# Kernel optimization log

Hardware: AMD Instinct MI355X
Metric: run time of the kernel (lower is better)

## Reference

```python
"""One inference step of a 4-layer hybrid decoder trunk (interleaved multi-scale pooling / GLA
mixers, squared-ReLU MLP, DeepNorm post-LayerNorm), run for a prompt group and a sample group
that share the same weights.

Inputs:
  x_prompt  (BATCH, SEQ, D_MODEL)            new sequences, positions 0..SEQ-1
  x_sample  (DEC_BATCH, DEC_SEQ, D_MODEL)    new tokens at positions PAST_LEN..PAST_LEN+DEC_SEQ-1
  state_pool (N_POOL_LAYERS, DEC_BATCH, POOL_CTX, D_MODEL)  last 15 input rows of each pooling layer
  state_gla  (N_GLA_LAYERS, DEC_BATCH, GLA_HEADS, GLA_DK, GLA_DV)  GLA recurrent state per layer/head
  weights (see setup_inputs)
Outputs (tuple):
  y_prompt          (BATCH, SEQ, D_MODEL)
  y_sample          (DEC_BATCH, DEC_SEQ, D_MODEL)
  new_pool_prompt   (N_POOL_LAYERS, BATCH, POOL_CTX, D_MODEL)
  new_gla_prompt    (N_GLA_LAYERS, BATCH, GLA_HEADS, GLA_DK, GLA_DV)
  new_pool_sample   (N_POOL_LAYERS, DEC_BATCH, POOL_CTX, D_MODEL)
  new_gla_sample    (N_GLA_LAYERS, DEC_BATCH, GLA_HEADS, GLA_DK, GLA_DV)
Layer i uses mixer (i mod 2): 0 = causal multi-scale pooling, 1 = gated linear attention.
Each layer: x <- LN(alpha*x + mixer(x)); x <- LN(alpha*x + mlp(x)).
"""
import jax, jax.numpy as jnp
from jax import lax

D_MODEL = 2048
BATCH = 4
SEQ = 2048
DEPTH = 4
DEC_BATCH = 128
DEC_SEQ = 1
PAST_LEN = 16384

N_MIXERS = 2
POOL_WINDOWS = (2, 4, 8, 16)
N_POOL_GROUPS = len(POOL_WINDOWS)
POOL_GROUP = D_MODEL // N_POOL_GROUPS
POOL_CTX = max(POOL_WINDOWS) - 1
GLA_HEADS = 4
GLA_KEY_DIM = D_MODEL // 2
GLA_VAL_DIM = D_MODEL
GLA_DK = GLA_KEY_DIM // GLA_HEADS
GLA_DV = GLA_VAL_DIM // GLA_HEADS
GLA_GATE_RANK = 16
GLA_GATE_TEMP = 16.0
GLA_CHUNK = 16
GLA_IN = 2 * GLA_KEY_DIM + 2 * GLA_VAL_DIM + GLA_GATE_RANK
D_FF = 4 * D_MODEL
LN_EPS = 1e-5
RMS_EPS = 1e-5
DN_ALPHA = (2 * DEPTH) ** 0.25
DN_BETA = (8 * DEPTH) ** -0.25
N_POOL_LAYERS = (DEPTH + 1) // 2
N_GLA_LAYERS = DEPTH // 2


def layer_norm(x, g, b):
    xf = x.astype(jnp.float32)
    mu = jnp.mean(xf, axis=-1, keepdims=True)
    var = jnp.mean(jnp.square(xf - mu), axis=-1, keepdims=True)
    y = (xf - mu) * lax.rsqrt(var + LN_EPS) * g.astype(jnp.float32) + b.astype(jnp.float32)
    return y.astype(x.dtype)


def pool_mixer(x_ctx, x, pos0, w_groups, scale):
    """Causal multi-scale pooling: per channel group, trailing mean over w positions minus the token.
    x_ctx: (B, n_ctx, D) earlier rows (absolute position of x_ctx[:,0] is pos0); x: (B, L, D).
    Returns mixer output (B, L, D) and the last POOL_CTX rows of [x_ctx; x]."""
    n_ctx = x_ctx.shape[1]
    L = x.shape[1]
    xe = jnp.concatenate([x_ctx, x.astype(x_ctx.dtype)], axis=1)
    cs = jnp.cumsum(xe.astype(jnp.float32), axis=1)
    pos = pos0 + n_ctx + jnp.arange(L, dtype=jnp.int32)
    xf = x.astype(jnp.float32)
    outs = []
    for g, w in enumerate(POOL_WINDOWS):
        sl = slice(g * POOL_GROUP, (g + 1) * POOL_GROUP)
        csp = jnp.pad(cs[..., sl], ((0, 0), (w, 0), (0, 0)))
        win = csp[:, n_ctx + w:] - csp[:, n_ctx:n_ctx + L]
        count = jnp.minimum(pos + 1, w).astype(jnp.float32)[None, :, None]
        p = win / count - xf[..., sl]
        outs.append(jnp.einsum('blc,cd->bld', p, w_groups[g].astype(jnp.float32)))
    y = jnp.concatenate(outs, axis=-1) * scale.astype(jnp.float32)
    new_state = xe[:, -POOL_CTX:]
    return y.astype(x.dtype), new_state


def gla_mixer(x, s0, w_in, w_gate_up, gate_bias, norm_w, w_out):
    """Gated linear attention, per-token recurrence S_t = diag(a_t) S_{t-1} + k_t^T v_t, o_t = q_t S_t,
    evaluated in chunks of GLA_CHUNK with exact per-token causality. s0: (B, H, DK, DV)."""
    B, L, _ = x.shape
    K, V = GLA_KEY_DIM, GLA_VAL_DIM
    proj = jnp.einsum('bld,de->ble', x, w_in)
    q, k, v, og, gk_low = jnp.split(proj, [K, 2 * K, 2 * K + V, 2 * K + 2 * V], axis=-1)
    gk = jnp.einsum('blr,rk->blk', gk_low, w_gate_up) + gate_bias
    log_a = jax.nn.log_sigmoid(gk.astype(jnp.float32)) / GLA_GATE_TEMP
    q = q.astype(jnp.float32).reshape(B, L, GLA_HEADS, GLA_DK) * (GLA_DK ** -0.5)
    k = k.astype(jnp.float32).reshape(B, L, GLA_HEADS, GLA_DK)
    v = v.astype(jnp.float32).reshape(B, L, GLA_HEADS, GLA_DV)
    log_a = log_a.reshape(B, L, GLA_HEADS, GLA_DK)
    C = min(GLA_CHUNK, L)
    n_chunks = -(-L // C)
    pad = n_chunks * C - L

    def to_chunks(t):
        t = jnp.pad(t, ((0, 0), (0, pad), (0, 0), (0, 0)))
        t = t.reshape(B, n_chunks, C, GLA_HEADS, t.shape[-1])
        return jnp.transpose(t, (1, 0, 3, 2, 4))

    mask = jnp.tril(jnp.ones((C, C), dtype=bool))[:, :, None]

    def step(S, inp):
        qc, kc, vc, lac = inp
        bcum = jnp.cumsum(lac, axis=2)
        diff = bcum[:, :, :, None, :] - bcum[:, :, None, :, :]
        decay = jnp.exp(jnp.where(mask, diff, -jnp.inf))
        attn = jnp.einsum('bhik,bhjk,bhijk->bhij', qc, kc, decay)
        o = jnp.einsum('bhij,bhjv->bhiv', attn, vc) + \
            jnp.einsum('bhik,bhkv->bhiv', qc * jnp.exp(bcum), S)
        b_last = bcum[:, :, -1:, :]
        S_new = S * jnp.exp(b_last[:, :, 0, :, None]) + \
            jnp.einsum('bhjk,bhjv->bhkv', kc * jnp.exp(b_last - bcum), vc)
        return S_new, o

    S_final, o = lax.scan(step, s0.astype(jnp.float32),
                          (to_chunks(q), to_chunks(k), to_chunks(v), to_chunks(log_a)))
    o = jnp.transpose(o, (1, 0, 3, 2, 4)).reshape(B, n_chunks * C, GLA_HEADS, GLA_DV)[:, :L]
    o = o * lax.rsqrt(jnp.mean(jnp.square(o), axis=-1, keepdims=True) + RMS_EPS) * norm_w.astype(jnp.float32)
    o = o.reshape(B, L, V) * jax.nn.silu(og.astype(jnp.float32))
    y = jnp.einsum('blv,vd->bld', o.astype(x.dtype), w_out)
    return y, S_final.astype(x.dtype)


def sq_relu_mlp(x, w1, b1, w2, b2):
    h = jnp.square(jax.nn.relu(jnp.einsum('bld,df->blf', x, w1) + b1))
    return jnp.einsum('blf,fd->bld', h, w2) + b2


def trunk(x, pool_ctx, gla_init, pos0, pool_w, pool_scale, gla_w_in, gla_w_gate_up, gla_gate_bias,
          gla_norm_w, gla_w_out, ln_mix_g, ln_mix_b, mlp_w1, mlp_b1, mlp_w2, mlp_b2, ln_ffn_g, ln_ffn_b):
    pool_states, gla_states = [], []
    for i in range(DEPTH):
        j = i // N_MIXERS
        if i % N_MIXERS == 0:
            ctx = x[:, :0] if pool_ctx is None else pool_ctx[j]
            h, st = pool_mixer(ctx, x, pos0, pool_w[j], pool_scale[j])
            pool_states.append(st)
        else:
            s0 = (jnp.zeros((x.shape[0], GLA_HEADS, GLA_DK, GLA_DV), jnp.float32)
                  if gla_init is None else gla_init[j])
            h, st = gla_mixer(x, s0, gla_w_in[j], gla_w_gate_up[j], gla_gate_bias[j],
                              gla_norm_w[j], gla_w_out[j])
            gla_states.append(st)
        x = layer_norm(DN_ALPHA * x + h, ln_mix_g[i], ln_mix_b[i])
        x = layer_norm(DN_ALPHA * x + sq_relu_mlp(x, mlp_w1[i], mlp_b1[i], mlp_w2[i], mlp_b2[i]),
                       ln_ffn_g[i], ln_ffn_b[i])
    return x, jnp.stack(pool_states), jnp.stack(gla_states)


def setup_inputs(seed: int = 0) -> dict:
    key = jax.random.key(seed)
    ks = jax.random.split(key, 24)
    f32 = jnp.float32
    nrm = lambda k, shape, s: jax.random.normal(k, shape, f32) * s
    return {
        "x_prompt": nrm(ks[0], (BATCH, SEQ, D_MODEL), 1.0),
        "x_sample": nrm(ks[1], (DEC_BATCH, DEC_SEQ, D_MODEL), 1.0),
        "state_pool": nrm(ks[2], (N_POOL_LAYERS, DEC_BATCH, POOL_CTX, D_MODEL), 1.0),
        "state_gla": nrm(ks[3], (N_GLA_LAYERS, DEC_BATCH, GLA_HEADS, GLA_DK, GLA_DV), 0.5),
        "pool_w": nrm(ks[4], (N_POOL_LAYERS, N_POOL_GROUPS, POOL_GROUP, POOL_GROUP), POOL_GROUP ** -0.5 * DN_BETA),
        "pool_scale": 1.0 + nrm(ks[5], (N_POOL_LAYERS, D_MODEL), 0.1),
        "gla_w_in": nrm(ks[6], (N_GLA_LAYERS, D_MODEL, GLA_IN), D_MODEL ** -0.5),
        "gla_w_gate_up": nrm(ks[7], (N_GLA_LAYERS, GLA_GATE_RANK, GLA_KEY_DIM), GLA_GATE_RANK ** -0.5),
        "gla_gate_bias": nrm(ks[8], (N_GLA_LAYERS, GLA_KEY_DIM), 0.1),
        "gla_norm_w": 1.0 + nrm(ks[9], (N_GLA_LAYERS, GLA_DV), 0.1),
        "gla_w_out": nrm(ks[10], (N_GLA_LAYERS, GLA_VAL_DIM, D_MODEL), GLA_VAL_DIM ** -0.5 * DN_BETA),
        "ln_mix_g": 1.0 + nrm(ks[11], (DEPTH, D_MODEL), 0.1),
        "ln_mix_b": nrm(ks[12], (DEPTH, D_MODEL), 0.02),
        "mlp_w1": nrm(ks[13], (DEPTH, D_MODEL, D_FF), D_MODEL ** -0.5),
        "mlp_b1": nrm(ks[14], (DEPTH, D_FF), 0.02),
        "mlp_w2": nrm(ks[15], (DEPTH, D_FF, D_MODEL), D_FF ** -0.5 * DN_BETA),
        "mlp_b2": nrm(ks[16], (DEPTH, D_MODEL), 0.02),
        "ln_ffn_g": 1.0 + nrm(ks[17], (DEPTH, D_MODEL), 0.1),
        "ln_ffn_b": nrm(ks[18], (DEPTH, D_MODEL), 0.02),
    }


def reference(x_prompt, x_sample, state_pool, state_gla, pool_w, pool_scale, gla_w_in, gla_w_gate_up,
              gla_gate_bias, gla_norm_w, gla_w_out, ln_mix_g, ln_mix_b, mlp_w1, mlp_b1, mlp_w2, mlp_b2,
              ln_ffn_g, ln_ffn_b):
    y_prompt, new_pool_prompt, new_gla_prompt = trunk(
        x_prompt, None, None, 0, pool_w, pool_scale, gla_w_in, gla_w_gate_up, gla_gate_bias,
        gla_norm_w, gla_w_out, ln_mix_g, ln_mix_b, mlp_w1, mlp_b1, mlp_w2, mlp_b2, ln_ffn_g, ln_ffn_b)
    y_sample, new_pool_sample, new_gla_sample = trunk(
        x_sample, state_pool, state_gla, PAST_LEN - POOL_CTX, pool_w, pool_scale, gla_w_in,
        gla_w_gate_up, gla_gate_bias, gla_norm_w, gla_w_out, ln_mix_g, ln_mix_b, mlp_w1, mlp_b1,
        mlp_w2, mlp_b2, ln_ffn_g, ln_ffn_b)
    return (y_prompt, y_sample, new_pool_prompt, new_gla_prompt, new_pool_sample, new_gla_sample)
```

## Files before the change

### kernel.hip

```cpp
#include <hip/hip_runtime.h>
#include <cstdio>
#include <cstdint>

#ifndef MK_N_LAUNCHES
#define MK_N_LAUNCHES 1
#endif

#define RP_PRO 1
#define RP_POOL 1
#define RP_MLP 1
#define RP_GLAGEMM 1
#define RP_GLAMIX 1
#define RP_MICRO 1
#define RP_DEC 1
#define GAS __attribute__((address_space(1)))
#define LAS __attribute__((address_space(3)))
typedef unsigned short bf16;
typedef unsigned v4u __attribute__((ext_vector_type(4)));
typedef unsigned v2u __attribute__((ext_vector_type(2)));
typedef float f32x4 __attribute__((ext_vector_type(4)));
typedef float f32x16 __attribute__((ext_vector_type(16)));
typedef short bf16x8 __attribute__((ext_vector_type(8)));

constexpr int D = 2048, MP = 8192, MS = 128, MT = 8320, DFF = 8192, SEQ = 2048, NBAT = 4, NH = 4, DK = 256, DV = 512, KD = 1024;
constexpr int GIN = 6160, NRANK = 16, CH = 64, NCH = 32, PCTX = 15;
constexpr float ALPHA = 1.6817928305074290f;
constexpr float LN_EPS = 1e-5f, RMS_EPS = 1e-5f;
constexpr int NPHASE = 31;
constexpr int NWAVES = 8;

constexpr size_t O_YP = 0, O_YS = 16777216, O_PP = 17039360, O_GP = 17285120, O_PS = 21479424, O_GS = 29343744, O_END = 163561472;

constexpr size_t MiB = 1u << 20;
constexpr size_t WS_CTL = 0, CTL_ZERO_BYTES = 1 * MiB;
constexpr size_t WS_WP = 1 * MiB, WS_WIN = 5 * MiB, WS_WOUT = 54 * MiB, WS_W1 = 70 * MiB, WS_W2 = 198 * MiB;
constexpr size_t WS_X32 = 326 * MiB, WS_XB = 391 * MiB, WS_Y32 = 424 * MiB, WS_PB = 488 * MiB, WS_OB = 521 * MiB, WS_HB = 554 * MiB;
constexpr size_t WS_QK = 684 * MiB, WS_OG = 716 * MiB, WS_VT = 748 * MiB, WS_QT = 780 * MiB, WS_KT = 812 * MiB, WS_ST = 828 * MiB;
constexpr size_t WS_DEC = 956 * MiB, WS_GKL = 957 * MiB, WS_SQKV = 958 * MiB, WS_SLAB = 961 * MiB, WS_PAR = 965 * MiB, WS_WSUM = 966 * MiB, WS_END = 968 * MiB;
constexpr int PAR_PSCALE = 0, PAR_WGU = 4096, PAR_GBIAS = 36864, PAR_NORMW = 38912, PAR_LNMG = 39936, PAR_LNMB = 48128, PAR_B1 = 56320, PAR_B2 = 89088, PAR_LNFG = 97280, PAR_LNFB = 105472, PAR_END = 113664;
constexpr size_t WIN_LAYER = (size_t)GIN * D;
constexpr int CW_BAR = 4096;

constexpr int LDS_BYTES = 147456;
constexpr int MISC_OFF = 147200;

__device__ __forceinline__ unsigned cvt_pk_bf16(float lo, float hi) { unsigned r; asm volatile("v_cvt_pk_bf16_f32 %0, %1, %2" : "=v"(r) : "v"(lo), "v"(hi)); return r; }
__device__ __forceinline__ float bf2f(unsigned short b) { return __uint_as_float(((unsigned)b) << 16); }
__device__ __forceinline__ float wave_sum(float v) {
#pragma unroll
    for (int o = 1; o < 64; o <<= 1) v += __shfl_xor(v, o);
    return v;
}
__device__ __forceinline__ float logsigmoidf(float x) { return fminf(x, 0.f) - log1pf(expf(-fabsf(x))); }
__device__ __forceinline__ int fresh_tid() { int t = threadIdx.x; asm volatile("" : "+v"(t)); return t; }
#define LDS_WAIT() asm volatile("s_waitcnt lgkmcnt(0)" ::: "memory")
#define VM_WAIT() asm volatile("s_waitcnt vmcnt(0)" ::: "memory")

namespace pg8 {
#define PG8_LAS __attribute__((address_space(3)))
typedef unsigned short bf16_t;
typedef unsigned u32x4 __attribute__((ext_vector_type(4)));
constexpr int BM = 256, BK = 64, HALF = 128, HTB = HALF * BK * 2, STAGE_BYTES = 8 * HTB, NXCD = 8, WGM = 8;

__host__ __device__ __forceinline__ int lds_byte(int r, int c) { const int st = (r >> 4) * 2 + (c >> 5), rr = r & 15, cc = c & 31, ob = rr * 64 + cc * 2; return st * 1024 + (ob ^ (((ob >> 9) & 1) << 5)); }
__host__ __device__ __forceinline__ void stage_rc(int b, int& R, int& C) { const int st = b / 1024, sb = b % 1024, swz = sb ^ (((sb >> 9) & 1) << 5); R = (st >> 1) * 16 + swz / 64; C = (st & 1) * 32 + (swz % 64) / 2; }
__host__ __device__ __forceinline__ int perm32(int rho) { const int n = rho >> 4, i = rho & 15; return 8 * (i >> 2) + 4 * n + (i & 3); }

struct Unit { int pm, pn; };
struct Gemm { const bf16_t* A; const bf16_t* Bt; int lda, ldb, K, a_shift, a_step; };

struct StaticOrder {
    int nM, nN, nwg, G, c;
    __host__ __device__ void init(int M, int N, int G_, int c_) { nM = M / BM; nN = N / BM; nwg = nM * nN; G = G_; c = c_; }
    __host__ __device__ bool next(int i, Unit& u) const {
        const long L = (long)i * G + c; if (L >= nwg) return false;
        int wgid = (int)L; { const int q = nwg / NXCD, r = nwg % NXCD, xcd = wgid % NXCD, off = wgid / NXCD; wgid = (xcd < r ? xcd * (q + 1) : r * (q + 1) + (xcd - r) * q) + off; }
        const int nig = WGM * nN, gid = wgid / nig, fm = gid * WGM, gsz = (nM - fm) < WGM ? (nM - fm) : WGM;
        u.pm = fm + ((wgid % nig) % gsz); u.pn = (wgid % nig) / gsz; return true;
    }
    __device__ __forceinline__ void a_ready(const Unit&) const {}
    __device__ __forceinline__ void done(const Unit&) const {}
};

struct EpiF32 {
    static constexpr bool PERM = false, AFTER_DRAIN = false;
    float* C; int ldc;
    __device__ __forceinline__ void operator()(const f32x4 (&acc)[2][2][4][2], const Unit& u, int wr, int wc, int fr, int fq) const {
        const int row0 = u.pm * BM + wr * 64 + fr, col0 = u.pn * BM + wc * 32 + 4 * fq;
#pragma unroll
        for (int ai = 0; ai < 2; ++ai)
#pragma unroll
            for (int m = 0; m < 4; ++m) { float* rowp = C + (size_t)(row0 + ai * HALF + m * 16) * ldc + col0;
#pragma unroll
                for (int bj = 0; bj < 2; ++bj)
#pragma unroll
                    for (int n = 0; n < 2; ++n) *(f32x4*)(rowp + bj * HALF + n * 16) = acc[ai][bj][m][n]; }
    }
};
template <int ACT  > struct EpiBf16 {
    static constexpr bool PERM = true, AFTER_DRAIN = false;
    bf16_t* O; int ldc; const float* bias; int split_cols; size_t split_stride;
    __device__ __forceinline__ void operator()(const f32x4 (&acc)[2][2][4][2], const Unit& u, int wr, int wc, int fr, int fq) const {
        const int row0 = u.pm * BM + wr * 64 + fr; int colt = u.pn * BM; bf16_t* base = O;
        if (split_cols) { const int t = colt / split_cols; base += (size_t)t * split_stride; colt -= t * split_cols; }
        const int col0 = colt + wc * 32 + 8 * fq, bcol0 = u.pn * BM + wc * 32 + 8 * fq;
        f32x4 bv[2][2];
#pragma unroll
        for (int bj = 0; bj < 2; ++bj)
#pragma unroll
            for (int n = 0; n < 2; ++n) bv[bj][n] = bias ? *(const f32x4*)(bias + bcol0 + bj * HALF + 4 * n) : (f32x4){0.f, 0.f, 0.f, 0.f};
#pragma unroll
        for (int ai = 0; ai < 2; ++ai)
#pragma unroll
            for (int m = 0; m < 4; ++m) { bf16_t* rowp = base + (size_t)(row0 + ai * HALF + m * 16) * ldc + col0;
#pragma unroll
                for (int bj = 0; bj < 2; ++bj) { f32x4 v0 = acc[ai][bj][m][0] + bv[bj][0], v1 = acc[ai][bj][m][1] + bv[bj][1];
                    if (ACT == 1) {
#pragma unroll
                        for (int j = 0; j < 4; ++j) { const float a = fmaxf(v0[j], 0.f), b = fmaxf(v1[j], 0.f); v0[j] = a * a; v1[j] = b * b; } }
                    u32x4 w; w.x = cvt_pk_bf16(v0[0], v0[1]); w.y = cvt_pk_bf16(v0[2], v0[3]); w.z = cvt_pk_bf16(v1[0], v1[1]); w.w = cvt_pk_bf16(v1[2], v1[3]);
                    *(u32x4*)(rowp + bj * HALF) = w; } }
    }
};

template <class Epi, class Sched, bool ALIGN_EPI = false>
__device__ __forceinline__ void gemm_phase(PG8_LAS unsigned char* lds, const Gemm g, const Sched& S, const Epi& E) {
    const int tid = fresh_tid(), wid = __builtin_amdgcn_readfirstlane(tid >> 6), lane = tid & 63, wr = wid >> 2, wc = wid & 3, fr = lane & 15, fq = lane >> 4;
    const int K = g.K, nt = K / BK;
    unsigned voffA[2], voffB[2];
#pragma unroll
    for (int i = 0; i < 2; ++i) { int R, C; stage_rc(tid * 16 + i * 8192, R, C); const int Rb = Epi::PERM ? ((R & ~31) + perm32(R & 31)) : R;
        voffA[i] = (unsigned)(R * g.lda + C) * 2u; voffB[i] = (unsigned)(Rb * g.ldb + C) * 2u; }
    const size_t kstep = (size_t)(BK * 2);
    const size_t hstepA = (size_t)HALF * g.lda * 2, hstepB = (size_t)HALF * g.ldb * 2;
    const size_t tstepA = 2 * hstepA, tstepB = 2 * hstepB;
    const unsigned ldsw = (unsigned)wid * 1024u;
    const int aoff = lds_byte(wr * 64 + fr, fq * 8), boff = lds_byte(wc * 32 + fr, fq * 8);
#define PG8_SA(b, h) (((b) * 2 + (h)) * HTB)
#define PG8_SB(b, h) ((4 + (b) * 2 + (h)) * HTB)
#define PG8_STAGE(bufoff, gbase, voff) do { _Pragma("unroll") for (int _i = 0; _i < 2; ++_i) \
        __builtin_amdgcn_global_load_lds((const unsigned*)((const char*)(gbase) + (voff)[_i]), (PG8_LAS unsigned*)(lds + (bufoff) + ldsw + _i * 8192), 16, 0, 0); } while (0)
#define PG8_LDA(dst, b, h) do { _Pragma("unroll") for (int m = 0; m < 4; ++m) _Pragma("unroll") for (int k = 0; k < 2; ++k) dst[m][k] = *(const PG8_LAS bf16x8*)(lds + PG8_SA(b, h) + aoff + m * 2048 + k * 1024); } while (0)
#define PG8_LDB(dst, b, h) do { _Pragma("unroll") for (int n = 0; n < 2; ++n) _Pragma("unroll") for (int k = 0; k < 2; ++k) dst[n][k] = *(const PG8_LAS bf16x8*)(lds + PG8_SB(b, h) + boff + n * 2048 + k * 1024); } while (0)
#define PG8_MMA(ai, bj, At, Bt) do { __builtin_amdgcn_s_setprio(1); _Pragma("unroll") for (int m = 0; m < 4; ++m) _Pragma("unroll") for (int n = 0; n < 2; ++n) _Pragma("unroll") for (int k = 0; k < 2; ++k) \
        acc[ai][bj][m][n] = __builtin_amdgcn_mfma_f32_16x16x32_bf16(Bt[n][k], At[m][k], acc[ai][bj][m][n], 0, 0, 0); __builtin_amdgcn_s_setprio(0); } while (0)
#define PG8_WAIT_V(n) asm volatile("s_waitcnt vmcnt(" #n ")" ::: "memory")
#define PG8_WAIT_L(n) asm volatile("s_waitcnt lgkmcnt(" #n ")" ::: "memory")
#define PG8_BAR __builtin_amdgcn_s_barrier()
#define PG8_SCHED __builtin_amdgcn_sched_barrier(0)
#define PG8_APTR(u) ((const char*)g.A + (size_t)(u).pm * tstepA + (size_t)((u).pn >> g.a_shift) * (size_t)g.a_step)
#define PG8_BPTR(u) ((const char*)g.Bt + (size_t)(u).pn * tstepB)
    Unit cur, nxt; int ui = 0;
    if (!S.next(0, cur)) return;
    f32x4 acc[2][2][4][2];
#pragma unroll
    for (int a = 0; a < 2; ++a)
#pragma unroll
        for (int b = 0; b < 2; ++b)
#pragma unroll
            for (int m = 0; m < 4; ++m)
#pragma unroll
                for (int n = 0; n < 2; ++n) acc[a][b][m][n] = (f32x4){0.f, 0.f, 0.f, 0.f};
    bf16x8 At[4][2], B0[2][2], B1[2][2];
    const char* cA = PG8_APTR(cur); const char* cB = PG8_BPTR(cur);
    S.a_ready(cur);
    PG8_STAGE(PG8_SB(0, 0), cB, voffB); PG8_STAGE(PG8_SB(0, 1), cB + hstepB, voffB); PG8_STAGE(PG8_SA(0, 0), cA, voffA); PG8_STAGE(PG8_SA(0, 1), cA + hstepA, voffA);
    if (wr == 1) PG8_BAR;
    PG8_WAIT_V(2); PG8_BAR;
    PG8_STAGE(PG8_SB(1, 0), cB + kstep, voffB); PG8_STAGE(PG8_SA(1, 0), cA + kstep, voffA); PG8_STAGE(PG8_SB(1, 1), cB + hstepB + kstep, voffB);
    PG8_WAIT_V(6); PG8_BAR;
    for (;;) {
        const bool has_next = S.next(ui + 1, nxt);
        const char* nA = has_next ? PG8_APTR(nxt) : cA; const char* nB = has_next ? PG8_BPTR(nxt) : cB;
        for (int t = 0; t < nt; t += 2) {
            const bool last = (t == nt - 2);
            const char* a1 = cA + (size_t)(t + 1) * kstep;
            const char* a2 = last ? nA : cA + (size_t)(t + 2) * kstep; const char* b2 = last ? nB : cB + (size_t)(t + 2) * kstep;
            const char* a3 = a2 + kstep; const char* b3 = b2 + kstep;
            if (last && has_next) S.a_ready(nxt);
            PG8_LDB(B0, 0, 0); PG8_LDB(B1, 0, 1); PG8_SCHED; PG8_LDA(At, 0, 0); PG8_STAGE(PG8_SA(1, 1), a1 + hstepA, voffA);
            PG8_WAIT_V(8); PG8_WAIT_L(0); PG8_BAR; PG8_MMA(0, 0, At, B0); PG8_MMA(0, 1, At, B1); PG8_BAR; PG8_SCHED;
            PG8_LDA(At, 0, 1); PG8_STAGE(PG8_SB(0, 0), b2, voffB); PG8_STAGE(PG8_SB(0, 1), b2 + hstepB, voffB); PG8_STAGE(PG8_SA(0, 0), a2, voffA);
            PG8_WAIT_V(8); PG8_WAIT_L(0); PG8_BAR; PG8_MMA(1, 0, At, B0); PG8_MMA(1, 1, At, B1); PG8_BAR; PG8_SCHED;
            PG8_LDB(B0, 1, 0); PG8_LDB(B1, 1, 1); PG8_SCHED; PG8_LDA(At, 1, 0); PG8_STAGE(PG8_SA(0, 1), a2 + hstepA, voffA);
            PG8_WAIT_V(8); PG8_WAIT_L(0); PG8_BAR; PG8_MMA(0, 0, At, B0); PG8_MMA(0, 1, At, B1); PG8_BAR; PG8_SCHED;
            PG8_LDA(At, 1, 1); PG8_STAGE(PG8_SB(1, 0), b3, voffB); PG8_STAGE(PG8_SB(1, 1), b3 + hstepB, voffB); PG8_STAGE(PG8_SA(1, 0), a3, voffA);
            PG8_WAIT_V(8); PG8_WAIT_L(0); PG8_BAR; PG8_MMA(1, 0, At, B0); PG8_MMA(1, 1, At, B1); PG8_BAR; PG8_SCHED;
        }
        if constexpr (ALIGN_EPI) { if (wr == 0) PG8_BAR; }
        E(acc, cur, wr, wc, fr, fq); S.done(cur);
        if (!has_next) break;
#pragma unroll
        for (int a = 0; a < 2; ++a)
#pragma unroll
            for (int b = 0; b < 2; ++b)
#pragma unroll
                for (int m = 0; m < 4; ++m)
#pragma unroll
                    for (int n = 0; n < 2; ++n) acc[a][b][m][n] = (f32x4){0.f, 0.f, 0.f, 0.f};
        cur = nxt; cA = nA; cB = nB; ++ui;
        if constexpr (ALIGN_EPI) { if (wr == 1) PG8_BAR; }
    }
    PG8_WAIT_V(0);
    if constexpr (!ALIGN_EPI) { if (wr == 0) PG8_BAR; }
    PG8_BAR;
#undef PG8_SA
#undef PG8_SB
#undef PG8_STAGE
#undef PG8_LDA
#undef PG8_LDB
#undef PG8_MMA
#undef PG8_WAIT_V
#undef PG8_WAIT_L
#undef PG8_BAR
#undef PG8_SCHED
#undef PG8_APTR
#undef PG8_BPTR
}
}

#define XB_TMO      128
#define XB_XCNT(j)  (256  + 64 * (j))
#define XB_XSUB(j)  (1280 + 64 * (j))
#define XB_XGEN(j)  (2304 + 64 * (j))
#define XB_TOP      3328
#define XB_TOPGEN   3392
#define XCD_BAR_WORDS 3456
#define XB_SPIN_CAP (1u << 18)

__device__ __forceinline__ unsigned xb_ld(unsigned* p)              { return __hip_atomic_load(p, __ATOMIC_RELAXED, __HIP_MEMORY_SCOPE_AGENT); }
__device__ __forceinline__ unsigned xb_add(unsigned* p, unsigned v) { return __hip_atomic_fetch_add(p, v, __ATOMIC_RELAXED, __HIP_MEMORY_SCOPE_AGENT); }
__device__ __forceinline__ unsigned xb_xcc_id() { return (unsigned)__builtin_amdgcn_s_getreg((3 << 11) | 20) & 0xFu; }
#define XB_SPIN(cond, bar) do { unsigned _sp = 0; while (cond) { __builtin_amdgcn_s_sleep(1); \
    if ((++_sp & 255u) == 0u) { if (xb_ld(&(bar)[XB_TMO])) break; if (_sp > XB_SPIN_CAP) { atomicAdd(&(bar)[XB_TMO], 1u); break; } } } } while (0)

struct XcdBarrier { unsigned* bar; unsigned x; volatile LAS unsigned* st; };

__device__ __forceinline__ XcdBarrier xcd_barrier_post(unsigned* bar, volatile LAS unsigned* st) {
    XcdBarrier b; b.bar = bar; b.x = xb_xcc_id(); b.st = st;
    if (threadIdx.x == 0) (void)xb_add(&bar[XB_XCNT(b.x)], 1u);
    return b;
}
__device__ __forceinline__ void xcd_barrier_complete(unsigned* bar, unsigned x, unsigned& nloc, unsigned& nx) {
    const unsigned G = gridDim.x * gridDim.y * gridDim.z;
    unsigned sum, cnt, mine, sp = 0u;
    for (;;) {
        sum = 0u; cnt = 0u; mine = 0u;
#pragma unroll
        for (unsigned j = 0; j < 16; ++j) { const unsigned c = xb_ld(&bar[XB_XCNT(j)]); sum += c; cnt += (c > 0u) ? 1u : 0u; mine = (j == x) ? c : mine; }
        if (sum == G) break;
        __builtin_amdgcn_s_sleep(1);
        if ((++sp & 255u) == 0u) { if (xb_ld(&bar[XB_TMO])) break; if (sp > XB_SPIN_CAP) { atomicAdd(&bar[XB_TMO], 1u); break; } }
    }
    nloc = mine > 0u ? mine : 1u; nx = cnt > 0u ? cnt : 1u;
}
__device__ __forceinline__ void xcd_barrier(const XcdBarrier& b) {
    asm volatile("s_waitcnt vmcnt(0)" ::: "memory");
    __syncthreads();
    if (threadIdx.x == 0) {
        unsigned* bar = b.bar;
        __builtin_amdgcn_s_waitcnt(0);
        unsigned nloc = b.st[0], nx = b.st[1];
        if (nloc == 0u) { xcd_barrier_complete(bar, b.x, nloc, nx); b.st[0] = nloc; b.st[1] = nx; }
        const unsigned old = xb_add(&bar[XB_XSUB(b.x)], 1u);
        const unsigned gen = old / nloc;
        if (old + 1u == (gen + 1u) * nloc) {
            __builtin_amdgcn_fence(__ATOMIC_RELEASE, "agent");
            asm volatile("s_waitcnt vmcnt(0)" ::: "memory");
            const unsigned og = xb_add(&bar[XB_TOP], 1u);
            const unsigned tg = og / nx;
            if (og + 1u == (tg + 1u) * nx) xb_add(&bar[XB_TOPGEN], 1u);
            else XB_SPIN(xb_ld(&bar[XB_TOPGEN]) == tg, bar);
            __builtin_amdgcn_fence(__ATOMIC_ACQUIRE, "agent");
            xb_add(&bar[XB_XGEN(b.x)], 1u);
            asm volatile("s_waitcnt vmcnt(0)" ::: "memory");
        } else {
            XB_SPIN(xb_ld(&bar[XB_XGEN(b.x)]) == gen, bar);
            __builtin_amdgcn_fence(__ATOMIC_ACQUIRE, "agent");
            asm volatile("s_waitcnt vmcnt(0)" ::: "memory");
        }
    }
    __syncthreads();
}

__device__ __forceinline__ void tr_item(const float* W, int ldw, int k0, int n0, bf16* WT, int ldk, int drow0, LAS float* scr, int lane) {
    const int lc = lane & 15, lr = lane >> 4;
#pragma unroll 4
    for (int i = 0; i < 16; ++i) {
        const int kk = 4 * i + lr;
        const f32x4 v = *(const f32x4*)(W + (size_t)(k0 + kk) * ldw + n0 + 4 * lc);
        LAS float* s = scr + kk * 65 + 4 * lc;
        s[0] = v[0]; s[1] = v[1]; s[2] = v[2]; s[3] = v[3];
    }
    LDS_WAIT(); asm volatile("" ::: "memory");
    const int c = lane & 7;
#pragma unroll
    for (int j = 0; j < 8; ++j) { const int n = (lane >> 3) + 8 * j; const LAS float* s = scr + (8 * c) * 65 + n;
        v4u o; o.x = cvt_pk_bf16(s[0 * 65], s[1 * 65]); o.y = cvt_pk_bf16(s[2 * 65], s[3 * 65]); o.z = cvt_pk_bf16(s[4 * 65], s[5 * 65]); o.w = cvt_pk_bf16(s[6 * 65], s[7 * 65]);
        *(v4u*)(WT + (size_t)(drow0 + n) * ldk + k0 + 8 * c) = o; }
    LDS_WAIT(); asm volatile("" ::: "memory");
}

struct Ctx { unsigned char* ws; float* out; const float* sgla; };
struct Ptrs {
    const float *state_gla, *pool_scale, *w_gu, *gate_bias, *norm_w, *ln_mix_g, *ln_mix_b, *b1, *b2, *ln_ffn_g, *ln_ffn_b, *WSUM;
    float* out;
    bf16 *WP, *WIN, *WOUT, *W1, *W2, *XB, *PB, *OB, *HB, *QK, *OG, *VT, *QT, *KT, *ST;
    bf16* YB;
    float *DEC, *GKL, *SQKV, *SLAB;
};
__device__ __forceinline__ Ptrs make_ptrs(const Ctx& C) {
    Ptrs P; unsigned char* ws = C.ws; float* par = (float*)(ws + WS_PAR);
    P.state_gla = C.sgla; P.out = C.out;
    P.pool_scale = par + PAR_PSCALE; P.w_gu = par + PAR_WGU; P.gate_bias = par + PAR_GBIAS; P.norm_w = par + PAR_NORMW; P.ln_mix_g = par + PAR_LNMG; P.ln_mix_b = par + PAR_LNMB;
    P.b1 = par + PAR_B1; P.b2 = par + PAR_B2; P.ln_ffn_g = par + PAR_LNFG; P.ln_ffn_b = par + PAR_LNFB; P.WSUM = (const float*)(ws + WS_WSUM);
    P.WP = (bf16*)(ws + WS_WP); P.WIN = (bf16*)(ws + WS_WIN); P.WOUT = (bf16*)(ws + WS_WOUT); P.W1 = (bf16*)(ws + WS_W1); P.W2 = (bf16*)(ws + WS_W2);
    P.XB = (bf16*)(ws + WS_XB); P.PB = (bf16*)(ws + WS_PB); P.OB = (bf16*)(ws + WS_OB); P.HB = (bf16*)(ws + WS_HB);
    P.QK = (bf16*)(ws + WS_QK); P.OG = (bf16*)(ws + WS_OG); P.VT = (bf16*)(ws + WS_VT); P.QT = (bf16*)(ws + WS_QT); P.KT = (bf16*)(ws + WS_KT); P.ST = (bf16*)(ws + WS_ST);
    P.YB = (bf16*)(ws + WS_Y32); P.DEC = (float*)(ws + WS_DEC); P.GKL = (float*)(ws + WS_GKL); P.SQKV = (float*)(ws + WS_SQKV); P.SLAB = (float*)(ws + WS_SLAB);
    return P;
}

struct Args { const float* in[19]; float* out; unsigned char* ws; int ph_lo, ph_hi; };
__device__ __forceinline__ void copy_par(const float* src, float* dst, int n, int gtid, int NGT) { for (int e = gtid; e < n; e += NGT) dst[e] = src[e]; }
__device__ __forceinline__ void prologue_phase(const Args& A, LAS unsigned char* lds, int bid, int G) {
    const int tid = fresh_tid(), lane = tid & 63, wave = __builtin_amdgcn_readfirstlane(tid >> 6);
    const int gw = bid * NWAVES + wave, NGW = G * NWAVES, gtid = bid * (NWAVES * 64) + tid, NGT = G * NWAVES * 64;
    unsigned char* ws = A.ws;
    const float *xp = A.in[0], *xs = A.in[1], *state_pool = A.in[2], *pool_w = A.in[4], *w_in = A.in[6], *w_out = A.in[10], *w1 = A.in[13], *w2 = A.in[15];
    bf16 *WP = (bf16*)(ws + WS_WP), *WIN = (bf16*)(ws + WS_WIN), *WOUT = (bf16*)(ws + WS_WOUT), *W1 = (bf16*)(ws + WS_W1), *W2 = (bf16*)(ws + WS_W2);
    LAS float* scr = (LAS float*)(lds + wave * 16640);
    constexpr int T_POOL = 8 * 64, T_IN = 2 * 32 * 96, T_OUT = 2 * 32 * 32, T_1 = 4 * 32 * 128, T_2 = 4 * 128 * 32;
    constexpr int NT = T_POOL + T_IN + T_OUT + T_1 + T_2;
    for (int it = gw; it < NT; it += NGW) {
        int r = it;
        if (r < T_POOL) { const int mtx = r >> 6, t = r & 63, kb = t >> 3, nb = t & 7;
            tr_item(pool_w + (size_t)mtx * 512 * 512, 512, kb * 64, nb * 64, WP + (size_t)mtx * 512 * 512, 512, nb * 64, scr, lane); continue; }
        r -= T_POOL;
        if (r < T_IN) { const int l = r / (32 * 96), t = r % (32 * 96), kb = t / 96, nb = t % 96; const int n0 = nb * 64;
            const int drow = n0 < 2048 ? n0 : (n0 < 4096 ? n0 + 2048 : n0 - 2048);
            tr_item(w_in + (size_t)l * D * GIN, GIN, kb * 64, n0, WIN + (size_t)l * WIN_LAYER, D, drow, scr, lane); continue; }
        r -= T_IN;
        if (r < T_OUT) { const int l = r >> 10, t = r & 1023, kb = t >> 5, nb = t & 31;
            tr_item(w_out + (size_t)l * D * D, D, kb * 64, nb * 64, WOUT + (size_t)l * D * D, D, nb * 64, scr, lane); continue; }
        r -= T_OUT;
        if (r < T_1) { const int l = r >> 12, t = r & 4095, kb = t >> 7, nb = t & 127;
            tr_item(w1 + (size_t)l * D * DFF, DFF, kb * 64, nb * 64, W1 + (size_t)l * D * DFF, D, nb * 64, scr, lane); continue; }
        r -= T_1;
        { const int l = r >> 12, t = r & 4095, kb = t >> 5, nb = t & 31;
            tr_item(w2 + (size_t)l * DFF * D, D, kb * 64, nb * 64, W2 + (size_t)l * DFF * D, DFF, nb * 64, scr, lane); }
    }
    for (int e = gtid; e < 2 * NRANK * D; e += NGT) { const int l = e / (NRANK * D), rem = e % (NRANK * D), n = rem / D, k = rem % D;
        const float v = w_in[(size_t)l * D * GIN + (size_t)k * GIN + 6144 + n];
        WIN[(size_t)l * WIN_LAYER + (size_t)(6144 + n) * D + k] = (bf16)(cvt_pk_bf16(v, 0.f) & 0xffffu); }
    bf16* XB = (bf16*)(ws + WS_XB);
    for (int e = gtid; e < MT * D / 4; e += NGT) {
        const size_t o = (size_t)e * 4; const int r = (int)(o / D), c = (int)(o % D);
        const f32x4 v = r < MP ? *(const f32x4*)(xp + o) : *(const f32x4*)(xs + (o - (size_t)MP * D));
        v2u w; w.x = cvt_pk_bf16(v[0], v[1]); w.y = cvt_pk_bf16(v[2], v[3]); *(v2u*)(XB + o) = w;
        if (r < MP) { const int b = r / SEQ, l = r % SEQ; if (l >= SEQ - PCTX) *(f32x4*)(A.out + O_PP + ((size_t)b * PCTX + (l - (SEQ - PCTX))) * D + c) = v; }
        else *(f32x4*)(A.out + O_PS + ((size_t)(r - MP) * PCTX + (PCTX - 1)) * D + c) = v;
    }
    float* par = (float*)(ws + WS_PAR);
    copy_par(A.in[5], par + PAR_PSCALE, 2 * D, gtid, NGT);           copy_par(A.in[7], par + PAR_WGU, 2 * NRANK * KD, gtid, NGT);
    copy_par(A.in[8], par + PAR_GBIAS, 2 * KD, gtid, NGT);           copy_par(A.in[9], par + PAR_NORMW, 2 * DV, gtid, NGT);
    copy_par(A.in[11], par + PAR_LNMG, 4 * D, gtid, NGT);            copy_par(A.in[12], par + PAR_LNMB, 4 * D, gtid, NGT);
    copy_par(A.in[14], par + PAR_B1, 4 * DFF, gtid, NGT);            copy_par(A.in[16], par + PAR_B2, 4 * D, gtid, NGT);
    copy_par(A.in[17], par + PAR_LNFG, 4 * D, gtid, NGT);            copy_par(A.in[18], par + PAR_LNFB, 4 * D, gtid, NGT);
    float* WSUM = (float*)(ws + WS_WSUM);
    for (int e = gtid; e < 2 * MS * (D / 4); e += NGT) {
        const int c = (e % (D / 4)) * 4, js = e / (D / 4);
        const int w = 2 << (c >> 9);
        const float* ctx = state_pool + (size_t)js * PCTX * D + c;
        float* octx = A.out + O_PS + (size_t)js * PCTX * D + c;
        f32x4 s = (f32x4){0.f, 0.f, 0.f, 0.f};
        for (int i = 0; i < PCTX; ++i) { const f32x4 cv = *(const f32x4*)(ctx + (size_t)i * D);
            if (i >= PCTX - (w - 1)) s += cv;
            if (i >= 1) *(f32x4*)(octx + (size_t)(i - 1) * D) = cv; }
        *(f32x4*)(WSUM + (size_t)js * D + c) = s;
    }
}

__device__ __forceinline__ void unpack8(const v4u w, float (&f)[8]) {
    f[0] = __uint_as_float(w.x << 16); f[1] = __uint_as_float(w.x & 0xffff0000u); f[2] = __uint_as_float(w.y << 16); f[3] = __uint_as_float(w.y & 0xffff0000u);
    f[4] = __uint_as_float(w.z << 16); f[5] = __uint_as_float(w.z & 0xffff0000u); f[6] = __uint_as_float(w.w << 16); f[7] = __uint_as_float(w.w & 0xffff0000u);
}
__device__ __forceinline__ void ln_phase(const Ptrs& P, int nsplit, const float* bias, const float* scale, const float* gam, const float* bet, bool last, int gw, int NGW, int lane) {
    for (int r = gw; r < MT; r += NGW) {
        float v[4][8];
        const bf16* xr = P.XB + (size_t)r * D;
        if (r < MP) { const bf16* yr = P.YB + (size_t)r * D;
#pragma unroll
            for (int j = 0; j < 4; ++j) unpack8(*(const v4u*)(yr + 8 * lane + 512 * j), v[j]);
        } else {
#pragma unroll
            for (int j = 0; j < 4; ++j)
#pragma unroll
                for (int e = 0; e < 8; ++e) v[j][e] = 0.f;
            for (int s = 0; s < nsplit; ++s) { const float* yr = P.SLAB + ((size_t)s * MS + (r - MP)) * D;
#pragma unroll
                for (int j = 0; j < 4; ++j) { const f32x4 a = *(const f32x4*)(yr + 8 * lane + 512 * j), b = *(const f32x4*)(yr + 8 * lane + 512 * j + 4);
#pragma unroll
                    for (int e = 0; e < 4; ++e) { v[j][e] += a[e]; v[j][4 + e] += b[e]; } } }
        }
        float sum = 0.f;
#pragma unroll
        for (int j = 0; j < 4; ++j) { const int c = 8 * lane + 512 * j;
            float xv[8]; unpack8(*(const v4u*)(xr + c), xv);
            if (bias) { const f32x4 a = *(const f32x4*)(bias + c), b = *(const f32x4*)(bias + c + 4);
#pragma unroll
                for (int e = 0; e < 4; ++e) { v[j][e] += a[e]; v[j][4 + e] += b[e]; } }
            if (scale) { const f32x4 a = *(const f32x4*)(scale + c), b = *(const f32x4*)(scale + c + 4);
#pragma unroll
                for (int e = 0; e < 4; ++e) { v[j][e] *= a[e]; v[j][4 + e] *= b[e]; } }
#pragma unroll
            for (int e = 0; e < 8; ++e) { v[j][e] += ALPHA * xv[e]; sum += v[j][e]; } }
        const float mean = wave_sum(sum) * (1.f / D); float s2 = 0.f;
#pragma unroll
        for (int j = 0; j < 4; ++j)
#pragma unroll
            for (int e = 0; e < 8; ++e) { v[j][e] -= mean; s2 += v[j][e] * v[j][e]; }
        const float rstd = 1.0f / sqrtf(wave_sum(s2) * (1.f / D) + LN_EPS);
        float* o32 = r < MP ? P.out + O_YP + (size_t)r * D : P.out + O_YS + (size_t)(r - MP) * D;
        bf16* ob = P.XB + (size_t)r * D;
#pragma unroll
        for (int j = 0; j < 4; ++j) { const int c = 8 * lane + 512 * j;
            const f32x4 ga = *(const f32x4*)(gam + c), gb = *(const f32x4*)(gam + c + 4), ba = *(const f32x4*)(bet + c), bb = *(const f32x4*)(bet + c + 4);
            float y[8];
#pragma unroll
            for (int e = 0; e < 4; ++e) { y[e] = v[j][e] * rstd * ga[e] + ba[e]; y[4 + e] = v[j][4 + e] * rstd * gb[e] + bb[e]; }
            if (last) { *(f32x4*)(o32 + c) = (f32x4){y[0], y[1], y[2], y[3]}; *(f32x4*)(o32 + c + 4) = (f32x4){y[4], y[5], y[6], y[7]}; }
            else { v4u w; w.x = cvt_pk_bf16(y[0], y[1]); w.y = cvt_pk_bf16(y[2], y[3]); w.z = cvt_pk_bf16(y[4], y[5]); w.w = cvt_pk_bf16(y[6], y[7]); *(v4u*)(ob + c) = w; } }
    }
}

__device__ __forceinline__ f32x4 ld4bf(const bf16* p) { const v2u w = *(const v2u*)p; return (f32x4){__uint_as_float(w.x << 16), __uint_as_float(w.x & 0xffff0000u), __uint_as_float(w.y << 16), __uint_as_float(w.y & 0xffff0000u)}; }
__device__ __forceinline__ void pool_prep_phase(const Ptrs& P, int j, int bid, int G, int tid) {
    const int c = tid * 4, g = tid >> 7, w = 2 << g;
    const bf16* X = P.XB;
    for (int blk = bid; blk < MP / 32; blk += G) {
        const int r0 = blk * 32, b = r0 / SEQ, l0 = r0 % SEQ;
        f32x4 s = (f32x4){0.f, 0.f, 0.f, 0.f};
        for (int i = 1; i < w; ++i) { const int l = l0 - i; if (l >= 0) s += ld4bf(X + (size_t)(b * SEQ + l) * D + c); }
        for (int t = 0; t < 32; ++t) {
            const int l = l0 + t; const size_t ro = (size_t)(r0 + t) * D + c;
            const f32x4 xv = ld4bf(X + ro);
            s += xv;
            const float inv = 1.0f / (float)(l + 1 < w ? l + 1 : w);
            const f32x4 p = s * inv - xv;
            v2u o; o.x = cvt_pk_bf16(p[0], p[1]); o.y = cvt_pk_bf16(p[2], p[3]); *(v2u*)(P.PB + ro) = o;
            const int lo = l - w + 1; if (lo >= 0) s -= ld4bf(X + (size_t)(b * SEQ + lo) * D + c);
            if (j > 0 && l >= SEQ - PCTX) *(f32x4*)(P.out + O_PP + ((size_t)(j * NBAT + b) * PCTX + (l - (SEQ - PCTX))) * D + c) = xv;
        }
    }
    for (int sidx = bid; sidx < MS; sidx += G) {
        const size_t ro = (size_t)(MP + sidx) * D + c;
        const f32x4 xv = ld4bf(X + ro);
        const f32x4 s = xv + *(const f32x4*)(P.WSUM + (size_t)(j * MS + sidx) * D + c);
        if (j > 0) *(f32x4*)(P.out + O_PS + ((size_t)(j * MS + sidx) * PCTX + (PCTX - 1)) * D + c) = xv;
        const f32x4 p = s * (1.0f / (float)w) - xv;
        v2u o; o.x = cvt_pk_bf16(p[0], p[1]); o.y = cvt_pk_bf16(p[2], p[3]); *(v2u*)(P.PB + ro) = o;
    }
}

template <int NT, class F>
__device__ __forceinline__ void micro_unit(const bf16* A, int lda, const bf16* Bt, int ldb, int Kc, LAS unsigned char* lds, int tid, int wid, int lane, const F& store) {
    constexpr int PITCH = 16 * NT + 4, WSZ = 128 * PITCH;
    const int fr = lane & 15, fq = lane >> 4, kw = Kc >> 3;
    const bf16* ap = A + (size_t)fr * lda + wid * kw + fq * 8;
    const bf16* bp = Bt + (size_t)fr * ldb + wid * kw + fq * 8;
    f32x4 acc[8][NT];
#pragma unroll
    for (int m = 0; m < 8; ++m)
#pragma unroll
        for (int n = 0; n < NT; ++n) acc[m][n] = (f32x4){0.f, 0.f, 0.f, 0.f};
    for (int k = 0; k < kw; k += 64) {
        bf16x8 a[2][8], b[2][NT];
#pragma unroll
        for (int kk = 0; kk < 2; ++kk) {
#pragma unroll
            for (int m = 0; m < 8; ++m) a[kk][m] = *(const bf16x8*)(ap + (size_t)(16 * m) * lda + k + kk * 32);
#pragma unroll
            for (int n = 0; n < NT; ++n) b[kk][n] = *(const bf16x8*)(bp + (size_t)(16 * n) * ldb + k + kk * 32); }
#pragma unroll
        for (int kk = 0; kk < 2; ++kk)
#pragma unroll
            for (int m = 0; m < 8; ++m)
#pragma unroll
                for (int n = 0; n < NT; ++n) acc[m][n] = __builtin_amdgcn_mfma_f32_16x16x32_bf16(b[kk][n], a[kk][m], acc[m][n], 0, 0, 0);
    }
    LAS float* part = (LAS float*)lds + (wid & 3) * WSZ + fr * PITCH + 4 * fq;
    if (wid >= 4) {
#pragma unroll
        for (int m = 0; m < 8; ++m)
#pragma unroll
            for (int n = 0; n < NT; ++n) *(LAS f32x4*)(part + 16 * m * PITCH + 16 * n) = acc[m][n];
    }
    LDS_WAIT(); __syncthreads();
    if (wid < 4) {
#pragma unroll
        for (int m = 0; m < 8; ++m)
#pragma unroll
            for (int n = 0; n < NT; ++n) { acc[m][n] += *(LAS f32x4*)(part + 16 * m * PITCH + 16 * n); }
    }
    LDS_WAIT(); __syncthreads();
    if (wid < 4) {
#pragma unroll
        for (int m = 0; m < 8; ++m)
#pragma unroll
            for (int n = 0; n < NT; ++n) *(LAS f32x4*)(part + 16 * m * PITCH + 16 * n) = acc[m][n];
    }
    LDS_WAIT(); __syncthreads();
#pragma unroll
    for (int i = 0; i < NT; ++i) { const int idx = tid + 512 * i, row = idx / (4 * NT), c4 = (idx % (4 * NT)) * 4;
        const LAS float* q = (const LAS float*)lds + row * PITCH + c4;
        const f32x4 sum = (*(const LAS f32x4*)q + *(const LAS f32x4*)(q + WSZ)) + (*(const LAS f32x4*)(q + 2 * WSZ) + *(const LAS f32x4*)(q + 3 * WSZ));
        store(row, c4, sum); }
    __syncthreads();
}

__device__ __forceinline__ void gla_prep_item(const Ptrs& P, int j, int item, LAS unsigned char* lds, int tid) {
    const int h = item & 3, c = (item >> 2) & 31, b = item >> 7;
    const int k = tid & 255, half = tid >> 8, col = h * DK + k;
    const int t0 = b * SEQ + c * CH + half * 32;
    LAS float* tot = (LAS float*)lds;
    float wg[NRANK];
#pragma unroll
    for (int r = 0; r < NRANK; ++r) wg[r] = P.w_gu[(size_t)j * NRANK * KD + (size_t)r * KD + col];
    const float gb = P.gate_bias[(size_t)j * KD + col];
    float bc[32]; float run = 0.f;
#pragma unroll
    for (int t = 0; t < 32; ++t) {
        const float* gl = P.GKL + (size_t)(t0 + t) * NRANK;
        float gsum = gb;
#pragma unroll
        for (int r = 0; r < NRANK; ++r) gsum += gl[r] * wg[r];
        run += logsigmoidf(gsum) * (1.0f / 16.0f);
        bc[t] = run;
    }
    tot[half * 256 + k] = run;
    LDS_WAIT(); __syncthreads();
    const float t_lo = tot[k], t_hi = tot[256 + k];
    const float blast = t_lo + t_hi, add = half ? t_lo : 0.f;
    unsigned kh[16];
    const float qscale = 0.0625f;
#pragma unroll
    for (int t = 0; t < 32; t += 2) {
        float khat[2];
#pragma unroll
        for (int u = 0; u < 2; ++u) {
            const size_t ro = (size_t)(t0 + t + u) * D;
            const float bcv = bc[t + u] + add;
            const float qv = bf2f(P.QK[ro + col]), kv = bf2f(P.QK[ro + KD + col]);
            const float e = expf(bcv);
            P.QT[ro + col] = (bf16)(cvt_pk_bf16(qv * qscale * e, 0.f) & 0xffffu);
            P.QT[ro + KD + col] = (bf16)(cvt_pk_bf16(kv * expf(-bcv), 0.f) & 0xffffu);
            khat[u] = kv * expf(blast - bcv);
        }
        kh[t >> 1] = cvt_pk_bf16(khat[0], khat[1]);
    }
    bf16* kt = P.KT + (size_t)col * MP + t0;
#pragma unroll
    for (int q = 0; q < 4; ++q) { v4u o; o.x = kh[4 * q]; o.y = kh[4 * q + 1]; o.z = kh[4 * q + 2]; o.w = kh[4 * q + 3]; *(v4u*)(kt + 8 * q) = o; }
    if (half == 0) P.DEC[(size_t)(b * NCH + c) * KD + col] = expf(blast);
    __syncthreads();
}

__device__ __forceinline__ void gla_decode_item(const Ptrs& P, int j, int item, LAS unsigned char* lds, int tid) {
    const int h = item & 3, s = item >> 2;
    LAS float* sa = (LAS float*)lds;
    LAS float* sk = sa + 256;
    LAS float* sq = sk + 256;
    LAS float* so = sq + 256;
    LAS float* sr = so + 2048;
    const float* qkv = P.SQKV + (size_t)s * 6144;
    if (tid < 256) {
        const int col = h * DK + tid;
        const float* gl = P.GKL + (size_t)(MP + s) * NRANK;
        float gsum = P.gate_bias[(size_t)j * KD + col];
#pragma unroll
        for (int r = 0; r < NRANK; ++r) gsum += gl[r] * P.w_gu[(size_t)j * NRANK * KD + (size_t)r * KD + col];
        sa[tid] = expf(logsigmoidf(gsum) * (1.0f / 16.0f));
        sk[tid] = qkv[KD + col];
        sq[tid] = qkv[col] * 0.0625f;
    }
    LDS_WAIT(); __syncthreads();
    const int v4 = tid & 127, kq = tid >> 7;
    const f32x4 vv = *(const f32x4*)(qkv + 4096 + h * DV + 4 * v4);
    const size_t sbase = ((size_t)((j * MS + s) * NH + h)) * DK * DV + 4 * v4;
    const float* Sin = P.state_gla + sbase; float* Sout = P.out + O_GS + sbase;
    f32x4 o = (f32x4){0.f, 0.f, 0.f, 0.f};
#pragma unroll 8
    for (int i = 0; i < 64; ++i) { const int kk = kq + 4 * i;
        const f32x4 S = __builtin_nontemporal_load((const f32x4*)(Sin + (size_t)kk * DV));
        const f32x4 Sn = S * sa[kk] + vv * sk[kk];
        __builtin_nontemporal_store(Sn, (f32x4*)(Sout + (size_t)kk * DV));
        o += Sn * sq[kk]; }
    *(LAS f32x4*)(so + kq * 512 + 4 * v4) = o;
    LDS_WAIT(); __syncthreads();
    f32x4 ot = (f32x4){0.f, 0.f, 0.f, 0.f};
    if (tid < 128) {
        ot = *(LAS f32x4*)(so + 4 * tid) + *(LAS f32x4*)(so + 512 + 4 * tid) + *(LAS f32x4*)(so + 1024 + 4 * tid) + *(LAS f32x4*)(so + 1536 + 4 * tid);
        const float ss = wave_sum((ot[0] * ot[0] + ot[1] * ot[1]) + (ot[2] * ot[2] + ot[3] * ot[3]));
        if ((tid & 63) == 0) sr[tid >> 6] = ss;
    }
    LDS_WAIT(); __syncthreads();
    if (tid < 128) {
        const float rstd = 1.0f / sqrtf((sr[0] + sr[1]) * (1.0f / DV) + RMS_EPS);
        const f32x4 nw = *(const f32x4*)(P.norm_w + (size_t)j * DV + 4 * tid);
        const f32x4 og = *(const f32x4*)(qkv + 2048 + h * DV + 4 * tid);
        f32x4 y;
#pragma unroll
        for (int e = 0; e < 4; ++e) y[e] = ot[e] * rstd * nw[e] * (og[e] / (1.0f + expf(-og[e])));
        v2u w; w.x = cvt_pk_bf16(y[0], y[1]); w.y = cvt_pk_bf16(y[2], y[3]);
        *(v2u*)(P.OB + (size_t)(MP + s) * D + h * DV + 4 * tid) = w;
    }
    __syncthreads();
}

__device__ __forceinline__ void gla_scan_item(const Ptrs& P, int j, int u, int wid, int lane) {
    const int bh = u >> 4, tile = u & 15, tdk = tile >> 2, tdv = tile & 3, b = bh >> 2, h = bh & 3;
    const int wdv = wid & 3, wdk = wid >> 2, dv0 = tdv * 128 + wdv * 32, dk0 = tdk * 64 + wdk * 32;
    const int r32 = lane & 31, hi = lane >> 5;
    const bf16* vrow = P.VT + (size_t)(h * DV + dv0 + r32) * MP + b * SEQ + 8 * hi;
    const bf16* krow = P.KT + (size_t)(h * DK + dk0 + r32) * MP + b * SEQ + 8 * hi;
    const float* dec = P.DEC + (size_t)(b * NCH) * KD + h * DK + dk0 + r32;
    f32x16 acc;
#pragma unroll
    for (int r = 0; r < 16; ++r) acc[r] = 0.f;
    for (int c = 0; c < NCH; ++c) {
        bf16* stc = P.ST + ((size_t)(bh * NCH + c) * DV) * DK + dk0 + r32;
        bf16x8 a[4], bb[4];
#pragma unroll
        for (int kk = 0; kk < 4; ++kk) { a[kk] = *(const bf16x8*)(vrow + c * CH + kk * 16); bb[kk] = *(const bf16x8*)(krow + c * CH + kk * 16); }
        const float d = dec[(size_t)c * KD];
#pragma unroll
        for (int r = 0; r < 16; r += 2) { const unsigned w = cvt_pk_bf16(acc[r], acc[r + 1]);
            const int dva = dv0 + (r & 3) + 8 * (r >> 2) + 4 * hi;
            stc[(size_t)dva * DK] = (bf16)(w & 0xffffu); stc[(size_t)(dva + 1) * DK] = (bf16)(w >> 16); }
#pragma unroll
        for (int r = 0; r < 16; ++r) acc[r] *= d;
#pragma unroll
        for (int kk = 0; kk < 4; ++kk) acc = __builtin_amdgcn_mfma_f32_32x32x16_bf16(a[kk], bb[kk], acc, 0, 0, 0);
    }
    float* og = P.out + O_GP + ((size_t)((j * NBAT + b) * NH + h)) * DK * DV + (size_t)(dk0 + r32) * DV + dv0 + 4 * hi;
#pragma unroll
    for (int rg = 0; rg < 4; ++rg) *(f32x4*)(og + 8 * rg) = (f32x4){acc[4 * rg], acc[4 * rg + 1], acc[4 * rg + 2], acc[4 * rg + 3]};
}

__device__ __forceinline__ void gla_out_item(const Ptrs& P, int j, int item, LAS unsigned char* lds, int wid, int lane) {
    const int c = item & 31, bh = item >> 5, b = bh >> 2, h = bh & 3;
    const int t0 = b * SEQ + c * CH;
    const int fr = lane & 15, fq = lane >> 4;
    LAS bf16* attn = (LAS bf16*)lds;
    LAS float* ssq = (LAS float*)(lds + 64 * 72 * 2);
    {
        const int it = wid & 3, jh = wid >> 2;
        f32x4 a2[2] = {(f32x4){0.f, 0.f, 0.f, 0.f}, (f32x4){0.f, 0.f, 0.f, 0.f}};
        const bf16* qrow = P.QT + (size_t)(t0 + 16 * it + fr) * D + h * DK + 8 * fq;
        const bf16* krow0 = P.QT + (size_t)(t0 + 32 * jh + fr) * D + KD + h * DK + 8 * fq;
        const bf16* krow1 = krow0 + (size_t)16 * D;
#pragma unroll
        for (int k = 0; k < DK; k += 32) {
            const bf16x8 qa = *(const bf16x8*)(qrow + k), k0v = *(const bf16x8*)(krow0 + k), k1v = *(const bf16x8*)(krow1 + k);
            a2[0] = __builtin_amdgcn_mfma_f32_16x16x32_bf16(k0v, qa, a2[0], 0, 0, 0);
            a2[1] = __builtin_amdgcn_mfma_f32_16x16x32_bf16(k1v, qa, a2[1], 0, 0, 0);
        }
        const int i = 16 * it + fr;
#pragma unroll
        for (int jj = 0; jj < 2; ++jj) { const int j0 = 32 * jh + 16 * jj + 4 * fq;
            float v[4];
#pragma unroll
            for (int e = 0; e < 4; ++e) v[e] = (j0 + e <= i) ? a2[jj][e] : 0.f;
            v2u w; w.x = cvt_pk_bf16(v[0], v[1]); w.y = cvt_pk_bf16(v[2], v[3]);
            *(LAS v2u*)(attn + i * 72 + j0) = w; }
    }
    LDS_WAIT(); __syncthreads();
    f32x4 acc[4][4];
#pragma unroll
    for (int m = 0; m < 4; ++m)
#pragma unroll
        for (int n = 0; n < 4; ++n) acc[m][n] = (f32x4){0.f, 0.f, 0.f, 0.f};
    {
        const bf16* qrow = P.QT + (size_t)(t0 + fr) * D + h * DK + 8 * fq;
        const bf16* srow = P.ST + ((size_t)(bh * NCH + c) * DV + 64 * wid + fr) * DK + 8 * fq;
#pragma unroll 2
        for (int k = 0; k < DK; k += 32) {
            bf16x8 qa[4], sb[4];
#pragma unroll
            for (int m = 0; m < 4; ++m) qa[m] = *(const bf16x8*)(qrow + (size_t)(16 * m) * D + k);
#pragma unroll
            for (int n = 0; n < 4; ++n) sb[n] = *(const bf16x8*)(srow + (size_t)(16 * n) * DK + k);
#pragma unroll
            for (int m = 0; m < 4; ++m)
#pragma unroll
                for (int n = 0; n < 4; ++n) acc[m][n] = __builtin_amdgcn_mfma_f32_16x16x32_bf16(sb[n], qa[m], acc[m][n], 0, 0, 0);
        }
    }
    {
        const bf16* vrow = P.VT + (size_t)(h * DV + 64 * wid + fr) * MP + t0 + 8 * fq;
#pragma unroll
        for (int k = 0; k < CH; k += 32) {
            bf16x8 pa[4], vb[4];
#pragma unroll
            for (int m = 0; m < 4; ++m) pa[m] = *(const LAS bf16x8*)(attn + (16 * m + fr) * 72 + k + 8 * fq);
#pragma unroll
            for (int n = 0; n < 4; ++n) vb[n] = *(const bf16x8*)(vrow + (size_t)(16 * n) * MP + k);
#pragma unroll
            for (int m = 0; m < 4; ++m)
#pragma unroll
                for (int n = 0; n < 4; ++n) acc[m][n] = __builtin_amdgcn_mfma_f32_16x16x32_bf16(vb[n], pa[m], acc[m][n], 0, 0, 0);
        }
    }
#pragma unroll
    for (int m = 0; m < 4; ++m) { float s = 0.f;
#pragma unroll
        for (int n = 0; n < 4; ++n) s += (acc[m][n][0] * acc[m][n][0] + acc[m][n][1] * acc[m][n][1]) + (acc[m][n][2] * acc[m][n][2] + acc[m][n][3] * acc[m][n][3]);
        s += __shfl_xor(s, 16); s += __shfl_xor(s, 32);
        if (fq == 0) ssq[(16 * m + fr) * 8 + wid] = s; }
    LDS_WAIT(); __syncthreads();
#pragma unroll
    for (int m = 0; m < 4; ++m) {
        const LAS float* sp = ssq + (16 * m + fr) * 8;
        const float tot = ((sp[0] + sp[1]) + (sp[2] + sp[3])) + ((sp[4] + sp[5]) + (sp[6] + sp[7]));
        const float rstd = 1.0f / sqrtf(tot * (1.0f / DV) + RMS_EPS);
        const size_t ro = (size_t)(t0 + 16 * m + fr) * D + h * DV + 64 * wid + 4 * fq;
#pragma unroll
        for (int n = 0; n < 4; ++n) {
            const f32x4 nw = *(const f32x4*)(P.norm_w + (size_t)j * DV + 64 * wid + 16 * n + 4 * fq);
            const v2u ogb = *(const v2u*)(P.OG + ro + 16 * n);
            const float og[4] = {__uint_as_float(ogb.x << 16), __uint_as_float(ogb.x & 0xffff0000u), __uint_as_float(ogb.y << 16), __uint_as_float(ogb.y & 0xffff0000u)};
            float y[4];
#pragma unroll
            for (int e = 0; e < 4; ++e) y[e] = acc[m][n][e] * rstd * nw[e] * (og[e] / (1.0f + expf(-og[e])));
            v2u w; w.x = cvt_pk_bf16(y[0], y[1]); w.y = cvt_pk_bf16(y[2], y[3]);
            *(v2u*)(P.OB + ro + 16 * n) = w; }
    }
    __syncthreads();
}

__global__ void __launch_bounds__(NWAVES * 64, 2) mk_fwd(Args args) {
    extern __shared__ __attribute__((aligned(16))) unsigned char lds_raw[];
    LAS unsigned char* lds = (LAS unsigned char*)lds_raw;
    const int G = gridDim.x, bid = blockIdx.x;
    Ctx C; C.ws = args.ws; C.out = args.out; C.sgla = args.in[3];
    const int lo = args.ph_lo, hi = args.ph_hi;
#define IN(k) (lo <= (k) && (k) < hi)
#if MK_N_LAUNCHES == 1
    volatile LAS unsigned* MISC = (volatile LAS unsigned*)(lds + MISC_OFF);
    if (threadIdx.x < 64) MISC[threadIdx.x] = 0u;
    __syncthreads();
    XcdBarrier bar = xcd_barrier_post((unsigned*)(args.ws + WS_CTL) + CW_BAR, MISC + 8);
#define SEAM(k) do { if (IN(k) && IN((k) + 1)) xcd_barrier(bar); } while (0)
#else
#define SEAM(k) do { } while (0)
#endif
#define PH_IDS const int tid = fresh_tid(), lane = tid & 63, wave = __builtin_amdgcn_readfirstlane(tid >> 6); (void)lane; (void)wave; const Ptrs P = make_ptrs(C)
#define PH_GW const int gw = bid * NWAVES + wave, NGW = G * NWAVES

    if (IN(0)) { for (int rp = 0; rp < RP_PRO; ++rp) prologue_phase(args, lds, bid, G); }
    SEAM(0);

    for (int layer = 0; layer < 4; ++layer) {
        const int jj = layer >> 1;
        const int pb = 1 + jj * 15 + (layer & 1) * 6;
        int pm;
        if ((layer & 1) == 0) {
            if (IN(pb)) { PH_IDS; for (int rp = 0; rp < RP_POOL; ++rp) pool_prep_phase(P, jj, bid, G, tid); }
            SEAM(pb);
            if (IN(pb + 1)) { PH_IDS;
                pg8::Gemm g{P.PB, P.WP + (size_t)jj * 4 * 512 * 512, D, 512, 512, 1, 512 * 2};
                pg8::StaticOrder S; S.init(MP, D, G, bid);
                pg8::EpiBf16<0> E{P.YB, D, nullptr, 0, 0};
                for (int rp = 0; rp < RP_POOL; ++rp) pg8::gemm_phase<pg8::EpiBf16<0>, pg8::StaticOrder, true>(lds, g, S, E);
                for (int rp = 0; rp < RP_MICRO; ++rp) for (int u = bid; u < 64; u += G) {
                    const int gidx = u >> 4, ct = u & 15;
                    float* slab = P.SLAB + gidx * 512 + ct * 32;
                    micro_unit<2>(P.PB + (size_t)MP * D + gidx * 512, D, P.WP + ((size_t)(jj * 4 + gidx) * 512 + ct * 32) * 512, 512, 512, lds, tid, wave, lane,
                        [=](int r, int cc, const f32x4& v) { *(f32x4*)(slab + (size_t)r * D + cc) = v; });
                }
            }
            SEAM(pb + 1);
            if (IN(pb + 2)) { PH_IDS; PH_GW; ln_phase(P, 1, nullptr, P.pool_scale + (size_t)jj * D, P.ln_mix_g + (size_t)layer * D, P.ln_mix_b + (size_t)layer * D, false, gw, NGW, lane); }
            SEAM(pb + 2);
            pm = pb + 3;
        } else {
            if (IN(pb)) { PH_IDS;
                const bf16* win = P.WIN + (size_t)jj * WIN_LAYER;
                {
                    pg8::Gemm g{P.XB, win, D, D, D, 0, 0};
                    pg8::StaticOrder S; S.init(MP, 4096, G, bid);
                    pg8::EpiBf16<0> E{P.QK, D, nullptr, 2048, (size_t)(WS_OG - WS_QK) / 2};
                    for (int rp = 0; rp < RP_GLAGEMM; ++rp) pg8::gemm_phase<pg8::EpiBf16<0>, pg8::StaticOrder, true>(lds, g, S, E);
                }
                {
                    pg8::Gemm g{win + (size_t)4096 * D, P.XB, D, D, D, 0, 0};
                    pg8::StaticOrder S; S.init(2048, MP, G, bid);
                    pg8::EpiBf16<0> E{P.VT, MP, nullptr, 0, 0};
                    for (int rp = 0; rp < RP_GLAGEMM; ++rp) pg8::gemm_phase<pg8::EpiBf16<0>, pg8::StaticOrder, true>(lds, g, S, E);
                }
                for (int rp = 0; rp < RP_MICRO; ++rp) for (int u = bid; u < 192 + 65; u += G) {
                    if (u < 192) {
                        float* o = P.SQKV + u * 32;
                        micro_unit<2>(P.XB + (size_t)MP * D, D, win + (size_t)u * 32 * D, D, D, lds, tid, wave, lane,
                            [=](int r, int cc, const f32x4& v) { *(f32x4*)(o + (size_t)r * 6144 + cc) = v; });
                    } else {
                        const int rb = u - 192;
                        float* o = P.GKL + (size_t)rb * 128 * NRANK;
                        micro_unit<1>(P.XB + (size_t)rb * 128 * D, D, win + (size_t)6144 * D, D, D, lds, tid, wave, lane,
                            [=](int r, int cc, const f32x4& v) { *(f32x4*)(o + (size_t)r * NRANK + cc) = v; });
                    }
                }
            }
            SEAM(pb);
            if (IN(pb + 1)) { PH_IDS;
                for (int rp = 0; rp < RP_GLAMIX; ++rp) for (int it = bid; it < 512; it += G) gla_prep_item(P, jj, it, lds, tid);
                for (int rp = 0; rp < RP_DEC; ++rp) for (int it = bid; it < 512; it += G) gla_decode_item(P, jj, it, lds, tid);
            }
            SEAM(pb + 1);
            if (IN(pb + 2)) { PH_IDS; for (int rp = 0; rp < RP_GLAMIX; ++rp) for (int u = bid; u < 256; u += G) gla_scan_item(P, jj, u, wave, lane); }
            SEAM(pb + 2);
            if (IN(pb + 3)) { PH_IDS; for (int rp = 0; rp < RP_GLAMIX; ++rp) for (int it = bid; it < 512; it += G) gla_out_item(P, jj, it, lds, wave, lane); }
            SEAM(pb + 3);
            if (IN(pb + 4)) { PH_IDS;
                pg8::Gemm g{P.OB, P.WOUT + (size_t)jj * D * D, D, D, D, 0, 0};
                pg8::StaticOrder S; S.init(MP, D, G, bid);
                pg8::EpiBf16<0> E{P.YB, D, nullptr, 0, 0};
                for (int rp = 0; rp < RP_GLAGEMM; ++rp) pg8::gemm_phase<pg8::EpiBf16<0>, pg8::StaticOrder, true>(lds, g, S, E);
                for (int rp = 0; rp < RP_MICRO; ++rp) for (int u = bid; u < 256; u += G) {
                    const int ct = u & 63, ks = u >> 6;
                    float* slab = P.SLAB + (size_t)ks * MS * D + ct * 32;
                    micro_unit<2>(P.OB + (size_t)MP * D + ks * 512, D, P.WOUT + (size_t)jj * D * D + (size_t)ct * 32 * D + ks * 512, D, 512, lds, tid, wave, lane,
                        [=](int r, int cc, const f32x4& v) { *(f32x4*)(slab + (size_t)r * D + cc) = v; });
                }
            }
            SEAM(pb + 4);
            if (IN(pb + 5)) { PH_IDS; PH_GW; ln_phase(P, 4, nullptr, nullptr, P.ln_mix_g + (size_t)layer * D, P.ln_mix_b + (size_t)layer * D, false, gw, NGW, lane); }
            SEAM(pb + 5);
            pm = pb + 6;
        }
        if (IN(pm)) { PH_IDS;
            const bf16* w1 = P.W1 + (size_t)layer * D * DFF; const float* b1 = P.b1 + (size_t)layer * DFF;
            pg8::Gemm g{P.XB, w1, D, D, D, 0, 0};
            pg8::StaticOrder S; S.init(MP, DFF, G, bid);
            pg8::EpiBf16<1> E{P.HB, DFF, b1, 0, 0};
            for (int rp = 0; rp < RP_MLP; ++rp) pg8::gemm_phase<pg8::EpiBf16<1>, pg8::StaticOrder, true>(lds, g, S, E);
            for (int rp = 0; rp < RP_MICRO; ++rp) for (int u = bid; u < 256; u += G) {
                bf16* o = P.HB + (size_t)MP * DFF + u * 32; const float* bb = b1 + u * 32;
                micro_unit<2>(P.XB + (size_t)MP * D, D, w1 + (size_t)u * 32 * D, D, D, lds, tid, wave, lane,
                    [=](int r, int cc, const f32x4& v) { const f32x4 bv = *(const f32x4*)(bb + cc); float y[4];
#pragma unroll
                        for (int e = 0; e < 4; ++e) { const float a = fmaxf(v[e] + bv[e], 0.f); y[e] = a * a; }
                        v2u w; w.x = cvt_pk_bf16(y[0], y[1]); w.y = cvt_pk_bf16(y[2], y[3]); *(v2u*)(o + (size_t)r * DFF + cc) = w; });
            }
        }
        SEAM(pm);
        if (IN(pm + 1)) { PH_IDS;
            const bf16* w2 = P.W2 + (size_t)layer * DFF * D;
            pg8::Gemm g{P.HB, w2, DFF, DFF, DFF, 0, 0};
            pg8::StaticOrder S; S.init(MP, D, G, bid);
            pg8::EpiBf16<0> E{P.YB, D, nullptr, 0, 0};
            for (int rp = 0; rp < RP_MLP; ++rp) pg8::gemm_phase<pg8::EpiBf16<0>, pg8::StaticOrder, true>(lds, g, S, E);
            for (int rp = 0; rp < RP_MICRO; ++rp) for (int u = bid; u < 256; u += G) {
                const int ct = u & 63, ks = u >> 6;
                float* slab = P.SLAB + (size_t)ks * MS * D + ct * 32;
                micro_unit<2>(P.HB + (size_t)MP * DFF + ks * 2048, DFF, w2 + (size_t)ct * 32 * DFF + ks * 2048, DFF, 2048, lds, tid, wave, lane,
                    [=](int r, int cc, const f32x4& v) { *(f32x4*)(slab + (size_t)r * D + cc) = v; });
            }
        }
        SEAM(pm + 1);
        if (IN(pm + 2)) { PH_IDS; PH_GW; ln_phase(P, 4, P.b2 + (size_t)layer * D, nullptr, P.ln_ffn_g + (size_t)layer * D, P.ln_ffn_b + (size_t)layer * D, layer == 3, gw, NGW, lane); }
        if (layer < 3) SEAM(pm + 2);
    }
#undef IN
#undef SEAM
}

extern "C" void kernel_launch(void* const* d_in, const int* in_sizes, int n_in, void* d_out, int out_size, void* d_ws, size_t ws_size, hipStream_t stream) {
    static int grid = 0;
    if (grid == 0) {
        if (n_in != 19 || (size_t)out_size != O_END || ws_size < WS_END) { fprintf(stderr, "kernel_launch: unexpected shapes: n_in %d out %d ws %zu\n", n_in, out_size, ws_size); grid = -1; return; }
        int dev = 0, cus = 0, per_cu = 0;
        if (hipGetDevice(&dev) != hipSuccess || hipDeviceGetAttribute(&cus, hipDeviceAttributeMultiprocessorCount, dev) != hipSuccess) { grid = -1; return; }
        if (hipFuncSetAttribute((const void*)mk_fwd, hipFuncAttributeMaxDynamicSharedMemorySize, LDS_BYTES) != hipSuccess) { fprintf(stderr, "kernel_launch: hipFuncSetAttribute failed\n"); grid = -1; return; }
        if (hipOccupancyMaxActiveBlocksPerMultiprocessor(&per_cu, (const void*)mk_fwd, NWAVES * 64, LDS_BYTES) != hipSuccess || per_cu < 1)
            fprintf(stderr, "kernel_launch: occupancy query reports %d workgroups per CU\n", per_cu);
        (void)hipGetLastError();
        grid = cus;
    }
    if (grid < 0) return;
    if (hipMemsetAsync((char*)d_ws + WS_CTL, 0, CTL_ZERO_BYTES, stream) != hipSuccess) return;
    Args a{};
    for (int i = 0; i < 19; ++i) a.in[i] = (const float*)d_in[i];
    a.out = (float*)d_out; a.ws = (unsigned char*)d_ws;
    if (MK_N_LAUNCHES == 1) {
        a.ph_lo = 0; a.ph_hi = NPHASE;
        hipLaunchKernelGGL(mk_fwd, dim3(grid), dim3(NWAVES * 64), LDS_BYTES, stream, a);
    } else {
        for (int p = 0; p < NPHASE; ++p) { a.ph_lo = p; a.ph_hi = p + 1;
            hipLaunchKernelGGL(mk_fwd, dim3(grid), dim3(NWAVES * 64), LDS_BYTES, stream, a); }
    }
}
```

Before: 3.901 ms.

## Specialize GEMM strides at compile time and restructure GLA scan/out for fragment layout and LDS reuse

Makes the GEMM and micro-unit leading dimensions and K depth template constants, so address arithmetic folds at compile time and fewer registers are used. The GLA scan now processes four chunks per iteration, batching loads, and writes the chunk states in an MFMA-fragment-friendly layout with a software bf16 pack. The GLA output kernel stages Q/K rows in LDS once and reads states with coalesced fragment loads instead of strided global reads. It also replaces expf/log1pf with fast intrinsics in the gate math, which slightly lowers precision.

```diff
diff --git a/kernel.hip b/kernel.hip
--- a/kernel.hip
+++ b/kernel.hip
@@ -11,6 +11,9 @@
 #define RP_MLP 1
 #define RP_GLAGEMM 1
 #define RP_GLAMIX 1
+#define RP_PREP 1
+#define RP_SCAN 1
+#define RP_GOUT 1
 #define RP_MICRO 1
 #define RP_DEC 1
 #define GAS __attribute__((address_space(1)))
@@ -45,13 +48,15 @@
 constexpr int MISC_OFF = 147200;
 
 __device__ __forceinline__ unsigned cvt_pk_bf16(float lo, float hi) { unsigned r; asm volatile("v_cvt_pk_bf16_f32 %0, %1, %2" : "=v"(r) : "v"(lo), "v"(hi)); return r; }
+__device__ __forceinline__ unsigned pk_bf16_sw(float lo, float hi) { const unsigned a = __float_as_uint(lo), b = __float_as_uint(hi);
+    return ((a + 0x7fffu + ((a >> 16) & 1u)) >> 16) | ((b + 0x7fffu + ((b >> 16) & 1u)) & 0xffff0000u); }
 __device__ __forceinline__ float bf2f(unsigned short b) { return __uint_as_float(((unsigned)b) << 16); }
 __device__ __forceinline__ float wave_sum(float v) {
 #pragma unroll
     for (int o = 1; o < 64; o <<= 1) v += __shfl_xor(v, o);
     return v;
 }
-__device__ __forceinline__ float logsigmoidf(float x) { return fminf(x, 0.f) - log1pf(expf(-fabsf(x))); }
+__device__ __forceinline__ float logsigmoidf(float x) { return fminf(x, 0.f) - __logf(1.0f + __expf(-fabsf(x))); }
 __device__ __forceinline__ int fresh_tid() { int t = threadIdx.x; asm volatile("" : "+v"(t)); return t; }
 #define LDS_WAIT() asm volatile("s_waitcnt lgkmcnt(0)" ::: "memory")
 #define VM_WAIT() asm volatile("s_waitcnt vmcnt(0)" ::: "memory")
@@ -67,11 +72,12 @@
 __host__ __device__ __forceinline__ int perm32(int rho) { const int n = rho >> 4, i = rho & 15; return 8 * (i >> 2) + 4 * n + (i & 3); }
 
 struct Unit { int pm, pn; };
-struct Gemm { const bf16_t* A; const bf16_t* Bt; int lda, ldb, K, a_shift, a_step; };
-
-struct StaticOrder {
-    int nM, nN, nwg, G, c;
-    __host__ __device__ void init(int M, int N, int G_, int c_) { nM = M / BM; nN = N / BM; nwg = nM * nN; G = G_; c = c_; }
+struct Gemm { const bf16_t* A; const bf16_t* Bt; };
+
+template <int M_, int N_> struct StaticOrder {
+    static constexpr int nM = M_ / BM, nN = N_ / BM, nwg = nM * nN;
+    int G, c;
+    __host__ __device__ void init(int G_, int c_) { G = G_; c = c_; }
     __host__ __device__ bool next(int i, Unit& u) const {
         const long L = (long)i * G + c; if (L >= nwg) return false;
         int wgid = (int)L; { const int q = nwg / NXCD, r = nwg % NXCD, xcd = wgid % NXCD, off = wgid / NXCD; wgid = (xcd < r ? xcd * (q + 1) : r * (q + 1) + (xcd - r) * q) + off; }
@@ -123,17 +129,17 @@
     }
 };
 
-template <class Epi, class Sched, bool ALIGN_EPI = false>
+template <class Epi, class Sched, bool ALIGN_EPI, int LDA, int LDB, int KDIM, int A_SHIFT = 0, int A_STEP = 0>
 __device__ __forceinline__ void gemm_phase(PG8_LAS unsigned char* lds, const Gemm g, const Sched& S, const Epi& E) {
     const int tid = fresh_tid(), wid = __builtin_amdgcn_readfirstlane(tid >> 6), lane = tid & 63, wr = wid >> 2, wc = wid & 3, fr = lane & 15, fq = lane >> 4;
-    const int K = g.K, nt = K / BK;
+    constexpr int nt = KDIM / BK;
     unsigned voffA[2], voffB[2];
 #pragma unroll
     for (int i = 0; i < 2; ++i) { int R, C; stage_rc(tid * 16 + i * 8192, R, C); const int Rb = Epi::PERM ? ((R & ~31) + perm32(R & 31)) : R;
-        voffA[i] = (unsigned)(R * g.lda + C) * 2u; voffB[i] = (unsigned)(Rb * g.ldb + C) * 2u; }
-    const size_t kstep = (size_t)(BK * 2);
-    const size_t hstepA = (size_t)HALF * g.lda * 2, hstepB = (size_t)HALF * g.ldb * 2;
-    const size_t tstepA = 2 * hstepA, tstepB = 2 * hstepB;
+        voffA[i] = (unsigned)(R * LDA + C) * 2u; voffB[i] = (unsigned)(Rb * LDB + C) * 2u; }
+    constexpr size_t kstep = (size_t)(BK * 2);
+    constexpr size_t hstepA = (size_t)HALF * LDA * 2, hstepB = (size_t)HALF * LDB * 2;
+    constexpr size_t tstepA = 2 * hstepA, tstepB = 2 * hstepB;
     const unsigned ldsw = (unsigned)wid * 1024u;
     const int aoff = lds_byte(wr * 64 + fr, fq * 8), boff = lds_byte(wc * 32 + fr, fq * 8);
 #define PG8_SA(b, h) (((b) * 2 + (h)) * HTB)
@@ -148,7 +154,7 @@
 #define PG8_WAIT_L(n) asm volatile("s_waitcnt lgkmcnt(" #n ")" ::: "memory")
 #define PG8_BAR __builtin_amdgcn_s_barrier()
 #define PG8_SCHED __builtin_amdgcn_sched_barrier(0)
-#define PG8_APTR(u) ((const char*)g.A + (size_t)(u).pm * tstepA + (size_t)((u).pn >> g.a_shift) * (size_t)g.a_step)
+#define PG8_APTR(u) ((const char*)g.A + (size_t)(u).pm * tstepA + (size_t)((u).pn >> A_SHIFT) * (size_t)A_STEP)
 #define PG8_BPTR(u) ((const char*)g.Bt + (size_t)(u).pn * tstepB)
     Unit cur, nxt; int ui = 0;
     if (!S.next(0, cur)) return;
@@ -310,8 +316,10 @@
     float *DEC, *GKL, *SQKV, *SLAB;
 };
 __device__ __forceinline__ Ptrs make_ptrs(const Ctx& C) {
-    Ptrs P; unsigned char* ws = C.ws; float* par = (float*)(ws + WS_PAR);
-    P.state_gla = C.sgla; P.out = C.out;
+    Ptrs P; unsigned char* ws = C.ws; float* outp = C.out; const float* sgla = C.sgla;
+    asm volatile("" : "+s"(ws), "+s"(outp), "+s"(sgla));
+    float* par = (float*)(ws + WS_PAR);
+    P.state_gla = sgla; P.out = outp;
     P.pool_scale = par + PAR_PSCALE; P.w_gu = par + PAR_WGU; P.gate_bias = par + PAR_GBIAS; P.norm_w = par + PAR_NORMW; P.ln_mix_g = par + PAR_LNMG; P.ln_mix_b = par + PAR_LNMB;
     P.b1 = par + PAR_B1; P.b2 = par + PAR_B2; P.ln_ffn_g = par + PAR_LNFG; P.ln_ffn_b = par + PAR_LNFB; P.WSUM = (const float*)(ws + WS_WSUM);
     P.WP = (bf16*)(ws + WS_WP); P.WIN = (bf16*)(ws + WS_WIN); P.WOUT = (bf16*)(ws + WS_WOUT); P.W1 = (bf16*)(ws + WS_W1); P.W2 = (bf16*)(ws + WS_W2);
@@ -463,12 +471,13 @@
     }
 }
 
-template <int NT, class F>
-__device__ __forceinline__ void micro_unit(const bf16* A, int lda, const bf16* Bt, int ldb, int Kc, LAS unsigned char* lds, int tid, int wid, int lane, const F& store) {
-    constexpr int PITCH = 16 * NT + 4, WSZ = 128 * PITCH;
-    const int fr = lane & 15, fq = lane >> 4, kw = Kc >> 3;
-    const bf16* ap = A + (size_t)fr * lda + wid * kw + fq * 8;
-    const bf16* bp = Bt + (size_t)fr * ldb + wid * kw + fq * 8;
+template <int NT, int LDA, int LDB, int KC, class F>
+__device__ __forceinline__ void micro_unit(const bf16* A, const bf16* Bt, LAS unsigned char* lds, int tid, int wid, int lane, const F& store) {
+    constexpr int PITCH = 16 * NT + 4, WSZ = 128 * PITCH, kw = KC >> 3;
+    const int fr = lane & 15, fq = lane >> 4;
+    const unsigned voffA = (unsigned)(fr * LDA + fq * 8) * 2u, voffB = (unsigned)(fr * LDB + fq * 8) * 2u;
+    const char* abase = (const char*)(A + wid * kw);
+    const char* bbase = (const char*)(Bt + wid * kw);
     f32x4 acc[8][NT];
 #pragma unroll
     for (int m = 0; m < 8; ++m)
@@ -479,9 +488,9 @@
 #pragma unroll
         for (int kk = 0; kk < 2; ++kk) {
 #pragma unroll
-            for (int m = 0; m < 8; ++m) a[kk][m] = *(const bf16x8*)(ap + (size_t)(16 * m) * lda + k + kk * 32);
-#pragma unroll
-            for (int n = 0; n < NT; ++n) b[kk][n] = *(const bf16x8*)(bp + (size_t)(16 * n) * ldb + k + kk * 32); }
+            for (int m = 0; m < 8; ++m) a[kk][m] = *(const bf16x8*)(abase + (size_t)((16 * m) * LDA + k + kk * 32) * 2 + voffA);
+#pragma unroll
+            for (int n = 0; n < NT; ++n) b[kk][n] = *(const bf16x8*)(bbase + (size_t)((16 * n) * LDB + k + kk * 32) * 2 + voffB); }
 #pragma unroll
         for (int kk = 0; kk < 2; ++kk)
 #pragma unroll
@@ -552,17 +561,17 @@
             const size_t ro = (size_t)(t0 + t + u) * D;
             const float bcv = bc[t + u] + add;
             const float qv = bf2f(P.QK[ro + col]), kv = bf2f(P.QK[ro + KD + col]);
-            const float e = expf(bcv);
+            const float e = __expf(bcv);
             P.QT[ro + col] = (bf16)(cvt_pk_bf16(qv * qscale * e, 0.f) & 0xffffu);
-            P.QT[ro + KD + col] = (bf16)(cvt_pk_bf16(kv * expf(-bcv), 0.f) & 0xffffu);
-            khat[u] = kv * expf(blast - bcv);
+            P.QT[ro + KD + col] = (bf16)(cvt_pk_bf16(kv * __expf(-bcv), 0.f) & 0xffffu);
+            khat[u] = kv * __expf(blast - bcv);
         }
         kh[t >> 1] = cvt_pk_bf16(khat[0], khat[1]);
     }
     bf16* kt = P.KT + (size_t)col * MP + t0;
 #pragma unroll
     for (int q = 0; q < 4; ++q) { v4u o; o.x = kh[4 * q]; o.y = kh[4 * q + 1]; o.z = kh[4 * q + 2]; o.w = kh[4 * q + 3]; *(v4u*)(kt + 8 * q) = o; }
-    if (half == 0) P.DEC[(size_t)(b * NCH + c) * KD + col] = expf(blast);
+    if (half == 0) P.DEC[(size_t)(b * NCH + c) * KD + col] = __expf(blast);
     __syncthreads();
 }
 
@@ -622,47 +631,75 @@
     const int bh = u >> 4, tile = u & 15, tdk = tile >> 2, tdv = tile & 3, b = bh >> 2, h = bh & 3;
     const int wdv = wid & 3, wdk = wid >> 2, dv0 = tdv * 128 + wdv * 32, dk0 = tdk * 64 + wdk * 32;
     const int r32 = lane & 31, hi = lane >> 5;
+    const bf16* krow = P.KT + (size_t)(h * DK + dk0 + r32) * MP + b * SEQ + 8 * hi;
     const bf16* vrow = P.VT + (size_t)(h * DV + dv0 + r32) * MP + b * SEQ + 8 * hi;
-    const bf16* krow = P.KT + (size_t)(h * DK + dk0 + r32) * MP + b * SEQ + 8 * hi;
-    const float* dec = P.DEC + (size_t)(b * NCH) * KD + h * DK + dk0 + r32;
+    const float* dec = P.DEC + (size_t)(b * NCH) * KD + h * DK + dk0 + 4 * hi;
+    const int dv = dv0 + r32;
+    bf16* stw = P.ST + (size_t)(bh * NCH) * DV * DK + ((size_t)(((dv >> 4) * 8 + (dk0 >> 5)) * 4) * 16 + (dv & 15)) * 8 + 4 * hi;
     f32x16 acc;
 #pragma unroll
     for (int r = 0; r < 16; ++r) acc[r] = 0.f;
-    for (int c = 0; c < NCH; ++c) {
-        bf16* stc = P.ST + ((size_t)(bh * NCH + c) * DV) * DK + dk0 + r32;
-        bf16x8 a[4], bb[4];
-#pragma unroll
-        for (int kk = 0; kk < 4; ++kk) { a[kk] = *(const bf16x8*)(vrow + c * CH + kk * 16); bb[kk] = *(const bf16x8*)(krow + c * CH + kk * 16); }
-        const float d = dec[(size_t)c * KD];
-#pragma unroll
-        for (int r = 0; r < 16; r += 2) { const unsigned w = cvt_pk_bf16(acc[r], acc[r + 1]);
-            const int dva = dv0 + (r & 3) + 8 * (r >> 2) + 4 * hi;
-            stc[(size_t)dva * DK] = (bf16)(w & 0xffffu); stc[(size_t)(dva + 1) * DK] = (bf16)(w >> 16); }
-#pragma unroll
-        for (int r = 0; r < 16; ++r) acc[r] *= d;
-#pragma unroll
-        for (int kk = 0; kk < 4; ++kk) acc = __builtin_amdgcn_mfma_f32_32x32x16_bf16(a[kk], bb[kk], acc, 0, 0, 0);
-    }
-    float* og = P.out + O_GP + ((size_t)((j * NBAT + b) * NH + h)) * DK * DV + (size_t)(dk0 + r32) * DV + dv0 + 4 * hi;
-#pragma unroll
-    for (int rg = 0; rg < 4; ++rg) *(f32x4*)(og + 8 * rg) = (f32x4){acc[4 * rg], acc[4 * rg + 1], acc[4 * rg + 2], acc[4 * rg + 3]};
-}
-
-__device__ __forceinline__ void gla_out_item(const Ptrs& P, int j, int item, LAS unsigned char* lds, int wid, int lane) {
+    for (int c0 = 0; c0 < NCH; c0 += 4) {
+        bf16x8 a[4][4], bb[4][4]; f32x4 d[4][4];
+#pragma unroll
+        for (int cc = 0; cc < 4; ++cc) {
+#pragma unroll
+            for (int kk = 0; kk < 4; ++kk) { a[cc][kk] = *(const bf16x8*)(krow + (c0 + cc) * CH + kk * 16); bb[cc][kk] = *(const bf16x8*)(vrow + (c0 + cc) * CH + kk * 16); }
+#pragma unroll
+            for (int rg = 0; rg < 4; ++rg) d[cc][rg] = *(const f32x4*)(dec + (size_t)(c0 + cc) * KD + 8 * rg); }
+#pragma unroll
+        for (int cc = 0; cc < 4; ++cc) {
+            bf16* stc = stw + (size_t)(c0 + cc) * DV * DK;
+#pragma unroll
+            for (int rg = 0; rg < 4; ++rg) { v2u w; w.x = pk_bf16_sw(acc[4 * rg], acc[4 * rg + 1]); w.y = pk_bf16_sw(acc[4 * rg + 2], acc[4 * rg + 3]);
+                *(v2u*)(stc + rg * 128) = w; }
+#pragma unroll
+            for (int rg = 0; rg < 4; ++rg)
+#pragma unroll
+                for (int i = 0; i < 4; ++i) acc[4 * rg + i] *= d[cc][rg][i];
+#pragma unroll
+            for (int kk = 0; kk < 4; ++kk) acc = __builtin_amdgcn_mfma_f32_32x32x16_bf16(a[cc][kk], bb[cc][kk], acc, 0, 0, 0);
+        }
+    }
+    float* og = P.out + O_GP + ((size_t)((j * NBAT + b) * NH + h)) * DK * DV + (size_t)(dk0 + 4 * hi) * DV + dv;
+#pragma unroll
+    for (int rg = 0; rg < 4; ++rg)
+#pragma unroll
+        for (int i = 0; i < 4; ++i) og[(size_t)(8 * rg + i) * DV] = acc[4 * rg + i];
+}
+
+__device__ __forceinline__ void gla_out_item(const Ptrs& P, int j, int item, LAS unsigned char* lds, int tid, int wid, int lane) {
     const int c = item & 31, bh = item >> 5, b = bh >> 2, h = bh & 3;
     const int t0 = b * SEQ + c * CH;
     const int fr = lane & 15, fq = lane >> 4;
-    LAS bf16* attn = (LAS bf16*)lds;
-    LAS float* ssq = (LAS float*)(lds + 64 * 72 * 2);
+    constexpr int QP = 264;
+    LAS bf16* qs = (LAS bf16*)lds;
+    LAS bf16* ks = qs + 64 * QP;
+    LAS bf16* attn = ks + 64 * QP;
+    LAS float* ssq = (LAS float*)(attn + 64 * 72);
+    {
+        const int row = tid >> 3, pc = tid & 7;
+        const bf16* src = P.QT + (size_t)(t0 + row) * D + h * DK + pc * 32;
+        v4u q0 = *(const v4u*)(src), q1 = *(const v4u*)(src + 8), q2 = *(const v4u*)(src + 16), q3 = *(const v4u*)(src + 24);
+        v4u k0 = *(const v4u*)(src + KD), k1 = *(const v4u*)(src + KD + 8), k2 = *(const v4u*)(src + KD + 16), k3 = *(const v4u*)(src + KD + 24);
+        LAS v4u* qd = (LAS v4u*)(qs + row * QP + pc * 32); LAS v4u* kd = (LAS v4u*)(ks + row * QP + pc * 32);
+        qd[0] = q0; qd[1] = q1; qd[2] = q2; qd[3] = q3; kd[0] = k0; kd[1] = k1; kd[2] = k2; kd[3] = k3;
+    }
+    v2u ogb[4][4];
+#pragma unroll
+    for (int m = 0; m < 4; ++m)
+#pragma unroll
+        for (int n = 0; n < 4; ++n) ogb[m][n] = *(const v2u*)(P.OG + (size_t)(t0 + 16 * m + fr) * D + h * DV + 64 * wid + 16 * n + 4 * fq);
+    LDS_WAIT(); __syncthreads();
     {
         const int it = wid & 3, jh = wid >> 2;
         f32x4 a2[2] = {(f32x4){0.f, 0.f, 0.f, 0.f}, (f32x4){0.f, 0.f, 0.f, 0.f}};
-        const bf16* qrow = P.QT + (size_t)(t0 + 16 * it + fr) * D + h * DK + 8 * fq;
-        const bf16* krow0 = P.QT + (size_t)(t0 + 32 * jh + fr) * D + KD + h * DK + 8 * fq;
-        const bf16* krow1 = krow0 + (size_t)16 * D;
+        const LAS bf16* qrow = qs + (16 * it + fr) * QP + 8 * fq;
+        const LAS bf16* krow0 = ks + (32 * jh + fr) * QP + 8 * fq;
+        const LAS bf16* krow1 = krow0 + 16 * QP;
 #pragma unroll
         for (int k = 0; k < DK; k += 32) {
-            const bf16x8 qa = *(const bf16x8*)(qrow + k), k0v = *(const bf16x8*)(krow0 + k), k1v = *(const bf16x8*)(krow1 + k);
+            const bf16x8 qa = *(const LAS bf16x8*)(qrow + k), k0v = *(const LAS bf16x8*)(krow0 + k), k1v = *(const LAS bf16x8*)(krow1 + k);
             a2[0] = __builtin_amdgcn_mfma_f32_16x16x32_bf16(k0v, qa, a2[0], 0, 0, 0);
             a2[1] = __builtin_amdgcn_mfma_f32_16x16x32_bf16(k1v, qa, a2[1], 0, 0, 0);
         }
@@ -675,49 +712,58 @@
             v2u w; w.x = cvt_pk_bf16(v[0], v[1]); w.y = cvt_pk_bf16(v[2], v[3]);
             *(LAS v2u*)(attn + i * 72 + j0) = w; }
     }
-    LDS_WAIT(); __syncthreads();
     f32x4 acc[4][4];
 #pragma unroll
     for (int m = 0; m < 4; ++m)
 #pragma unroll
         for (int n = 0; n < 4; ++n) acc[m][n] = (f32x4){0.f, 0.f, 0.f, 0.f};
     {
-        const bf16* qrow = P.QT + (size_t)(t0 + fr) * D + h * DK + 8 * fq;
-        const bf16* srow = P.ST + ((size_t)(bh * NCH + c) * DV + 64 * wid + fr) * DK + 8 * fq;
-#pragma unroll 2
-        for (int k = 0; k < DK; k += 32) {
-            bf16x8 qa[4], sb[4];
-#pragma unroll
-            for (int m = 0; m < 4; ++m) qa[m] = *(const bf16x8*)(qrow + (size_t)(16 * m) * D + k);
-#pragma unroll
-            for (int n = 0; n < 4; ++n) sb[n] = *(const bf16x8*)(srow + (size_t)(16 * n) * DK + k);
-#pragma unroll
-            for (int m = 0; m < 4; ++m)
-#pragma unroll
-                for (int n = 0; n < 4; ++n) acc[m][n] = __builtin_amdgcn_mfma_f32_16x16x32_bf16(sb[n], qa[m], acc[m][n], 0, 0, 0);
-        }
-    }
+        const bf16* sfr = P.ST + (size_t)(bh * NCH + c) * DV * DK + ((size_t)(4 * wid) * 8 * 64 + lane) * 8;
+        const LAS bf16* qrow = qs + fr * QP + 8 * fq;
+#pragma unroll
+        for (int k4 = 0; k4 < 8; k4 += 4) {
+            bf16x8 sb[4][4];
+#pragma unroll
+            for (int kq = 0; kq < 4; ++kq)
+#pragma unroll
+                for (int n = 0; n < 4; ++n) sb[kq][n] = *(const bf16x8*)(sfr + ((size_t)(n * 8 + k4 + kq) * 64) * 8);
+#pragma unroll
+            for (int kq = 0; kq < 4; ++kq) {
+                bf16x8 qa[4];
+#pragma unroll
+                for (int m = 0; m < 4; ++m) qa[m] = *(const LAS bf16x8*)(qrow + 16 * m * QP + (k4 + kq) * 32);
+#pragma unroll
+                for (int m = 0; m < 4; ++m)
+#pragma unroll
+                    for (int n = 0; n < 4; ++n) acc[m][n] = __builtin_amdgcn_mfma_f32_16x16x32_bf16(sb[kq][n], qa[m], acc[m][n], 0, 0, 0);
+            }
+        }
+    }
+    LDS_WAIT(); __syncthreads();
     {
         const bf16* vrow = P.VT + (size_t)(h * DV + 64 * wid + fr) * MP + t0 + 8 * fq;
-#pragma unroll
-        for (int k = 0; k < CH; k += 32) {
-            bf16x8 pa[4], vb[4];
-#pragma unroll
-            for (int m = 0; m < 4; ++m) pa[m] = *(const LAS bf16x8*)(attn + (16 * m + fr) * 72 + k + 8 * fq);
-#pragma unroll
-            for (int n = 0; n < 4; ++n) vb[n] = *(const bf16x8*)(vrow + (size_t)(16 * n) * MP + k);
+        bf16x8 vb[2][4];
+#pragma unroll
+        for (int kq = 0; kq < 2; ++kq)
+#pragma unroll
+            for (int n = 0; n < 4; ++n) vb[kq][n] = *(const bf16x8*)(vrow + (size_t)(16 * n) * MP + kq * 32);
+#pragma unroll
+        for (int kq = 0; kq < 2; ++kq) {
+            bf16x8 pa[4];
+#pragma unroll
+            for (int m = 0; m < 4; ++m) pa[m] = *(const LAS bf16x8*)(attn + (16 * m + fr) * 72 + kq * 32 + 8 * fq);
 #pragma unroll
             for (int m = 0; m < 4; ++m)
 #pragma unroll
-                for (int n = 0; n < 4; ++n) acc[m][n] = __builtin_amdgcn_mfma_f32_16x16x32_bf16(vb[n], pa[m], acc[m][n], 0, 0, 0);
-        }
-    }
-#pragma unroll
-    for (int m = 0; m < 4; ++m) { float s = 0.f;
-#pragma unroll
-        for (int n = 0; n < 4; ++n) s += (acc[m][n][0] * acc[m][n][0] + acc[m][n][1] * acc[m][n][1]) + (acc[m][n][2] * acc[m][n][2] + acc[m][n][3] * acc[m][n][3]);
-        s += __shfl_xor(s, 16); s += __shfl_xor(s, 32);
-        if (fq == 0) ssq[(16 * m + fr) * 8 + wid] = s; }
+                for (int n = 0; n < 4; ++n) acc[m][n] = __builtin_amdgcn_mfma_f32_16x16x32_bf16(vb[kq][n], pa[m], acc[m][n], 0, 0, 0);
+        }
+    }
+#pragma unroll
+    for (int m = 0; m < 4; ++m) { float sq = 0.f;
+#pragma unroll
+        for (int n = 0; n < 4; ++n) sq += (acc[m][n][0] * acc[m][n][0] + acc[m][n][1] * acc[m][n][1]) + (acc[m][n][2] * acc[m][n][2] + acc[m][n][3] * acc[m][n][3]);
+        sq += __shfl_xor(sq, 16); sq += __shfl_xor(sq, 32);
+        if (fq == 0) ssq[(16 * m + fr) * 8 + wid] = sq; }
     LDS_WAIT(); __syncthreads();
 #pragma unroll
     for (int m = 0; m < 4; ++m) {
@@ -728,11 +774,10 @@
 #pragma unroll
         for (int n = 0; n < 4; ++n) {
             const f32x4 nw = *(const f32x4*)(P.norm_w + (size_t)j * DV + 64 * wid + 16 * n + 4 * fq);
-            const v2u ogb = *(const v2u*)(P.OG + ro + 16 * n);
-            const float og[4] = {__uint_as_float(ogb.x << 16), __uint_as_float(ogb.x & 0xffff0000u), __uint_as_float(ogb.y << 16), __uint_as_float(ogb.y & 0xffff0000u)};
+            const float og[4] = {__uint_as_float(ogb[m][n].x << 16), __uint_as_float(ogb[m][n].x & 0xffff0000u), __uint_as_float(ogb[m][n].y << 16), __uint_as_float(ogb[m][n].y & 0xffff0000u)};
             float y[4];
 #pragma unroll
-            for (int e = 0; e < 4; ++e) y[e] = acc[m][n][e] * rstd * nw[e] * (og[e] / (1.0f + expf(-og[e])));
+            for (int e = 0; e < 4; ++e) y[e] = acc[m][n][e] * rstd * nw[e] * (og[e] / (1.0f + __expf(-og[e])));
             v2u w; w.x = cvt_pk_bf16(y[0], y[1]); w.y = cvt_pk_bf16(y[2], y[3]);
             *(v2u*)(P.OB + ro + 16 * n) = w; }
     }
@@ -742,7 +787,7 @@
 __global__ void __launch_bounds__(NWAVES * 64, 2) mk_fwd(Args args) {
     extern __shared__ __attribute__((aligned(16))) unsigned char lds_raw[];
     LAS unsigned char* lds = (LAS unsigned char*)lds_raw;
-    const int G = gridDim.x, bid = blockIdx.x;
+    const int G0 = gridDim.x, bid0 = blockIdx.x;
     Ctx C; C.ws = args.ws; C.out = args.out; C.sgla = args.in[3];
     const int lo = args.ph_lo, hi = args.ph_hi;
 #define IN(k) (lo <= (k) && (k) < hi)
@@ -751,14 +796,14 @@
     if (threadIdx.x < 64) MISC[threadIdx.x] = 0u;
     __syncthreads();
     XcdBarrier bar = xcd_barrier_post((unsigned*)(args.ws + WS_CTL) + CW_BAR, MISC + 8);
-#define SEAM(k) do { if (IN(k) && IN((k) + 1)) xcd_barrier(bar); } while (0)
+#define SEAM(k) do { if (IN(k) && IN((k) + 1)) { XcdBarrier b2 = bar; asm volatile("" : "+s"(b2.bar), "+s"(b2.x)); xcd_barrier(b2); } } while (0)
 #else
 #define SEAM(k) do { } while (0)
 #endif
-#define PH_IDS const int tid = fresh_tid(), lane = tid & 63, wave = __builtin_amdgcn_readfirstlane(tid >> 6); (void)lane; (void)wave; const Ptrs P = make_ptrs(C)
+#define PH_IDS const int tid = fresh_tid(), lane = tid & 63, wave = __builtin_amdgcn_readfirstlane(tid >> 6); (void)lane; (void)wave; int bid = bid0, G = G0; asm volatile("" : "+s"(bid), "+s"(G)); const Ptrs P = make_ptrs(C)
 #define PH_GW const int gw = bid * NWAVES + wave, NGW = G * NWAVES
 
-    if (IN(0)) { for (int rp = 0; rp < RP_PRO; ++rp) prologue_phase(args, lds, bid, G); }
+    if (IN(0)) { for (int rp = 0; rp < RP_PRO; ++rp) prologue_phase(args, lds, bid0, G0); }
     SEAM(0);
 
     for (int layer = 0; layer < 4; ++layer) {
@@ -769,14 +814,14 @@
             if (IN(pb)) { PH_IDS; for (int rp = 0; rp < RP_POOL; ++rp) pool_prep_phase(P, jj, bid, G, tid); }
             SEAM(pb);
             if (IN(pb + 1)) { PH_IDS;
-                pg8::Gemm g{P.PB, P.WP + (size_t)jj * 4 * 512 * 512, D, 512, 512, 1, 512 * 2};
-                pg8::StaticOrder S; S.init(MP, D, G, bid);
+                pg8::Gemm g{P.PB, P.WP + (size_t)jj * 4 * 512 * 512};
+                pg8::StaticOrder<MP, D> S; S.init(G, bid);
                 pg8::EpiBf16<0> E{P.YB, D, nullptr, 0, 0};
-                for (int rp = 0; rp < RP_POOL; ++rp) pg8::gemm_phase<pg8::EpiBf16<0>, pg8::StaticOrder, true>(lds, g, S, E);
-                for (int rp = 0; rp < RP_MICRO; ++rp) for (int u = bid; u < 64; u += G) {
+                for (int rp = 0; rp < RP_POOL; ++rp) pg8::gemm_phase<pg8::EpiBf16<0>, pg8::StaticOrder<MP, D>, true, D, 512, 512, 1, 1024>(lds, g, S, E);
+                for (int uu = bid; uu < RP_MICRO * (64); uu += G) { const int u = uu % (64);
                     const int gidx = u >> 4, ct = u & 15;
                     float* slab = P.SLAB + gidx * 512 + ct * 32;
-                    micro_unit<2>(P.PB + (size_t)MP * D + gidx * 512, D, P.WP + ((size_t)(jj * 4 + gidx) * 512 + ct * 32) * 512, 512, 512, lds, tid, wave, lane,
+                    micro_unit<2, D, 512, 512>(P.PB + (size_t)MP * D + gidx * 512, P.WP + ((size_t)(jj * 4 + gidx) * 512 + ct * 32) * 512, lds, tid, wave, lane,
                         [=](int r, int cc, const f32x4& v) { *(f32x4*)(slab + (size_t)r * D + cc) = v; });
                 }
             }
@@ -788,49 +833,47 @@
             if (IN(pb)) { PH_IDS;
                 const bf16* win = P.WIN + (size_t)jj * WIN_LAYER;
                 {
-                    pg8::Gemm g{P.XB, win, D, D, D, 0, 0};
-                    pg8::StaticOrder S; S.init(MP, 4096, G, bid);
+                    pg8::Gemm g{P.XB, win};
+                    pg8::StaticOrder<MP, 4096> S; S.init(G, bid);
                     pg8::EpiBf16<0> E{P.QK, D, nullptr, 2048, (size_t)(WS_OG - WS_QK) / 2};
-                    for (int rp = 0; rp < RP_GLAGEMM; ++rp) pg8::gemm_phase<pg8::EpiBf16<0>, pg8::StaticOrder, true>(lds, g, S, E);
+                    for (int rp = 0; rp < RP_GLAGEMM; ++rp) pg8::gemm_phase<pg8::EpiBf16<0>, pg8::StaticOrder<MP, 4096>, true, D, D, D>(lds, g, S, E);
                 }
                 {
-                    pg8::Gemm g{win + (size_t)4096 * D, P.XB, D, D, D, 0, 0};
-                    pg8::StaticOrder S; S.init(2048, MP, G, bid);
+                    pg8::Gemm g{win + (size_t)4096 * D, P.XB};
+                    pg8::StaticOrder<2048, MP> S; S.init(G, bid);
                     pg8::EpiBf16<0> E{P.VT, MP, nullptr, 0, 0};
-                    for (int rp = 0; rp < RP_GLAGEMM; ++rp) pg8::gemm_phase<pg8::EpiBf16<0>, pg8::StaticOrder, true>(lds, g, S, E);
+                    for (int rp = 0; rp < RP_GLAGEMM; ++rp) pg8::gemm_phase<pg8::EpiBf16<0>, pg8::StaticOrder<2048, MP>, true, D, D, D>(lds, g, S, E);
                 }
-                for (int rp = 0; rp < RP_MICRO; ++rp) for (int u = bid; u < 192 + 65; u += G) {
-                    if (u < 192) {
-                        float* o = P.SQKV + u * 32;
-                        micro_unit<2>(P.XB + (size_t)MP * D, D, win + (size_t)u * 32 * D, D, D, lds, tid, wave, lane,
-                            [=](int r, int cc, const f32x4& v) { *(f32x4*)(o + (size_t)r * 6144 + cc) = v; });
-                    } else {
-                        const int rb = u - 192;
-                        float* o = P.GKL + (size_t)rb * 128 * NRANK;
-                        micro_unit<1>(P.XB + (size_t)rb * 128 * D, D, win + (size_t)6144 * D, D, D, lds, tid, wave, lane,
-                            [=](int r, int cc, const f32x4& v) { *(f32x4*)(o + (size_t)r * NRANK + cc) = v; });
-                    }
+                for (int uu = bid; uu < RP_MICRO * 192; uu += G) { const int u = uu % 192;
+                    float* o = P.SQKV + u * 32;
+                    micro_unit<2, D, D, D>(P.XB + (size_t)MP * D, win + (size_t)u * 32 * D, lds, tid, wave, lane,
+                        [=](int r, int cc, const f32x4& v) { *(f32x4*)(o + (size_t)r * 6144 + cc) = v; });
+                }
+                for (int uu = bid; uu < RP_MICRO * 65; uu += G) { const int rb = uu % 65;
+                    float* o = P.GKL + (size_t)rb * 128 * NRANK;
+                    micro_unit<1, D, D, D>(P.XB + (size_t)rb * 128 * D, win + (size_t)6144 * D, lds, tid, wave, lane,
+                        [=](int r, int cc, const f32x4& v) { *(f32x4*)(o + (size_t)r * NRANK + cc) = v; });
                 }
             }
             SEAM(pb);
             if (IN(pb + 1)) { PH_IDS;
-                for (int rp = 0; rp < RP_GLAMIX; ++rp) for (int it = bid; it < 512; it += G) gla_prep_item(P, jj, it, lds, tid);
+                for (int rp = 0; rp < RP_PREP; ++rp) for (int it = bid; it < 512; it += G) gla_prep_item(P, jj, it, lds, tid);
                 for (int rp = 0; rp < RP_DEC; ++rp) for (int it = bid; it < 512; it += G) gla_decode_item(P, jj, it, lds, tid);
             }
             SEAM(pb + 1);
-            if (IN(pb + 2)) { PH_IDS; for (int rp = 0; rp < RP_GLAMIX; ++rp) for (int u = bid; u < 256; u += G) gla_scan_item(P, jj, u, wave, lane); }
+            if (IN(pb + 2)) { PH_IDS; for (int rp = 0; rp < RP_SCAN; ++rp) for (int u = bid; u < 256; u += G) gla_scan_item(P, jj, u, wave, lane); }
             SEAM(pb + 2);
-            if (IN(pb + 3)) { PH_IDS; for (int rp = 0; rp < RP_GLAMIX; ++rp) for (int it = bid; it < 512; it += G) gla_out_item(P, jj, it, lds, wave, lane); }
+            if (IN(pb + 3)) { PH_IDS; for (int rp = 0; rp < RP_GOUT; ++rp) for (int it = bid; it < 512; it += G) gla_out_item(P, jj, it, lds, tid, wave, lane); }
             SEAM(pb + 3);
             if (IN(pb + 4)) { PH_IDS;
-                pg8::Gemm g{P.OB, P.WOUT + (size_t)jj * D * D, D, D, D, 0, 0};
-                pg8::StaticOrder S; S.init(MP, D, G, bid);
+                pg8::Gemm g{P.OB, P.WOUT + (size_t)jj * D * D};
+                pg8::StaticOrder<MP, D> S; S.init(G, bid);
                 pg8::EpiBf16<0> E{P.YB, D, nullptr, 0, 0};
-                for (int rp = 0; rp < RP_GLAGEMM; ++rp) pg8::gemm_phase<pg8::EpiBf16<0>, pg8::StaticOrder, true>(lds, g, S, E);
-                for (int rp = 0; rp < RP_MICRO; ++rp) for (int u = bid; u < 256; u += G) {
+                for (int rp = 0; rp < RP_GLAGEMM; ++rp) pg8::gemm_phase<pg8::EpiBf16<0>, pg8::StaticOrder<MP, D>, true, D, D, D>(lds, g, S, E);
+                for (int uu = bid; uu < RP_MICRO * (256); uu += G) { const int u = uu % (256);
                     const int ct = u & 63, ks = u >> 6;
                     float* slab = P.SLAB + (size_t)ks * MS * D + ct * 32;
-                    micro_unit<2>(P.OB + (size_t)MP * D + ks * 512, D, P.WOUT + (size_t)jj * D * D + (size_t)ct * 32 * D + ks * 512, D, 512, lds, tid, wave, lane,
+                    micro_unit<2, D, D, 512>(P.OB + (size_t)MP * D + ks * 512, P.WOUT + (size_t)jj * D * D + (size_t)ct * 32 * D + ks * 512, lds, tid, wave, lane,
                         [=](int r, int cc, const f32x4& v) { *(f32x4*)(slab + (size_t)r * D + cc) = v; });
                 }
             }
@@ -841,13 +884,13 @@
         }
         if (IN(pm)) { PH_IDS;
             const bf16* w1 = P.W1 + (size_t)layer * D * DFF; const float* b1 = P.b1 + (size_t)layer * DFF;
-            pg8::Gemm g{P.XB, w1, D, D, D, 0, 0};
-            pg8::StaticOrder S; S.init(MP, DFF, G, bid);
+            pg8::Gemm g{P.XB, w1};
+            pg8::StaticOrder<MP, DFF> S; S.init(G, bid);
             pg8::EpiBf16<1> E{P.HB, DFF, b1, 0, 0};
-            for (int rp = 0; rp < RP_MLP; ++rp) pg8::gemm_phase<pg8::EpiBf16<1>, pg8::StaticOrder, true>(lds, g, S, E);
-            for (int rp = 0; rp < RP_MICRO; ++rp) for (int u = bid; u < 256; u += G) {
+            for (int rp = 0; rp < RP_MLP; ++rp) pg8::gemm_phase<pg8::EpiBf16<1>, pg8::StaticOrder<MP, DFF>, true, D, D, D>(lds, g, S, E);
+            for (int uu = bid; uu < RP_MICRO * (256); uu += G) { const int u = uu % (256);
                 bf16* o = P.HB + (size_t)MP * DFF + u * 32; const float* bb = b1 + u * 32;
-                micro_unit<2>(P.XB + (size_t)MP * D, D, w1 + (size_t)u * 32 * D, D, D, lds, tid, wave, lane,
+                micro_unit<2, D, D, D>(P.XB + (size_t)MP * D, w1 + (size_t)u * 32 * D, lds, tid, wave, lane,
                     [=](int r, int cc, const f32x4& v) { const f32x4 bv = *(const f32x4*)(bb + cc); float y[4];
 #pragma unroll
                         for (int e = 0; e < 4; ++e) { const float a = fmaxf(v[e] + bv[e], 0.f); y[e] = a * a; }
@@ -857,14 +900,14 @@
         SEAM(pm);
         if (IN(pm + 1)) { PH_IDS;
             const bf16* w2 = P.W2 + (size_t)layer * DFF * D;
-            pg8::Gemm g{P.HB, w2, DFF, DFF, DFF, 0, 0};
-            pg8::StaticOrder S; S.init(MP, D, G, bid);
+            pg8::Gemm g{P.HB, w2};
+            pg8::StaticOrder<MP, D> S; S.init(G, bid);
             pg8::EpiBf16<0> E{P.YB, D, nullptr, 0, 0};
-            for (int rp = 0; rp < RP_MLP; ++rp) pg8::gemm_phase<pg8::EpiBf16<0>, pg8::StaticOrder, true>(lds, g, S, E);
-            for (int rp = 0; rp < RP_MICRO; ++rp) for (int u = bid; u < 256; u += G) {
+            for (int rp = 0; rp < RP_MLP; ++rp) pg8::gemm_phase<pg8::EpiBf16<0>, pg8::StaticOrder<MP, D>, true, DFF, DFF, DFF>(lds, g, S, E);
+            for (int uu = bid; uu < RP_MICRO * (256); uu += G) { const int u = uu % (256);
                 const int ct = u & 63, ks = u >> 6;
                 float* slab = P.SLAB + (size_t)ks * MS * D + ct * 32;
-                micro_unit<2>(P.HB + (size_t)MP * DFF + ks * 2048, DFF, w2 + (size_t)ct * 32 * DFF + ks * 2048, DFF, 2048, lds, tid, wave, lane,
+                micro_unit<2, DFF, DFF, 2048>(P.HB + (size_t)MP * DFF + ks * 2048, w2 + (size_t)ct * 32 * DFF + ks * 2048, lds, tid, wave, lane,
                     [=](int r, int cc, const f32x4& v) { *(f32x4*)(slab + (size_t)r * D + cc) = v; });
             }
         }
```

Result: faster. 3.717 ms (-4.7%).
